# Performance work log

Hardware: AMD Instinct MI355X
Metric: run time of the kernel (lower is better)

## Reference

```python
"""Hybrid bidirectional encoder trunk: 2 layers of Hymba-style parallel head groups.

Each layer: RMSNorm -> one combined input projection whose columns are split between
(A) multi-head latent attention (low-rank q / kv compression, decoupled rotary key) and
(B) grouped-query attention with per-head RMS-normalised q/k; both use 2-D axial rotary
positions over the token grid (row = t // GRID_W, col = t % GRID_W), both are bidirectional
and computed in 128-query blocks. Group outputs are concatenated into one output
projection, then RMSNorm -> squared-ReLU MLP. Final RMSNorm.

Inputs: x_prompt (BATCH, SEQ, D_MODEL), x_sample (DEC_BATCH, DEC_SEQ, D_MODEL), weights.
Outputs: (y_prompt (BATCH, SEQ, D_MODEL), y_sample (DEC_BATCH, DEC_SEQ, D_MODEL)).
"""
import jax, jax.numpy as jnp
from jax import lax
import numpy as np

D_MODEL = 1024
BATCH = 2
SEQ = 16384
DEPTH = 2
DEC_BATCH = 4
DEC_SEQ = 4096

GRID_W = 64
Q_BLOCK = 128
ROPE_THETA = 10000.0
NORM_EPS = 1e-6
MLA_HEADS = 4
MLA_Q_LORA = 384
MLA_KV_LORA = 256
MLA_NOPE = 128
MLA_ROPE = 64
MLA_V = 128
GQA_HEADS = 4
GQA_KV_HEADS = 2
GQA_HEAD_DIM = 128
MIX_WIDTH = MLA_HEADS * MLA_V + GQA_HEADS * GQA_HEAD_DIM
D_FF = 4 * D_MODEL
IN_SPLITS = (MLA_Q_LORA, MLA_KV_LORA, MLA_ROPE,
             GQA_HEADS * GQA_HEAD_DIM, GQA_KV_HEADS * GQA_HEAD_DIM, GQA_KV_HEADS * GQA_HEAD_DIM)
IN_WIDTH = sum(IN_SPLITS)
IN_OFFSETS = [int(o) for o in np.cumsum(IN_SPLITS)[:-1]]


def rmsnorm(x, g):
    x32 = x.astype(jnp.float32)
    y = x32 * lax.rsqrt(jnp.mean(x32 * x32, axis=-1, keepdims=True) + NORM_EPS)
    return (y * g.astype(jnp.float32)).astype(x.dtype)


def rope1d(x, pos):
    d = x.shape[-1]
    freqs = ROPE_THETA ** (-jnp.arange(0, d, 2, dtype=jnp.float32) / d)
    ang = pos.astype(jnp.float32)[:, None] * freqs[None, :]
    cos = jnp.cos(ang)[None, :, None, :]
    sin = jnp.sin(ang)[None, :, None, :]
    x32 = x.astype(jnp.float32)
    x1, x2 = x32[..., : d // 2], x32[..., d // 2:]
    return jnp.concatenate([x1 * cos - x2 * sin, x2 * cos + x1 * sin], axis=-1)


def axial_rope(x, rows):
    half = x.shape[-1] // 2
    row_pos = jnp.repeat(jnp.arange(rows), GRID_W)
    col_pos = jnp.tile(jnp.arange(GRID_W), rows)
    out = jnp.concatenate([rope1d(x[..., :half], row_pos), rope1d(x[..., half:], col_pos)], axis=-1)
    return out.astype(x.dtype)


def block_attention(q, k, v, scale):
    B, S, Hk, G, D = q.shape
    nb = S // Q_BLOCK
    qb = q.reshape(B, nb, Q_BLOCK, Hk, G, D).transpose(1, 0, 2, 3, 4, 5)

    def one_block(qblk):
        s = jnp.einsum('bqhgd,bkhd->bhgqk', qblk, k, preferred_element_type=jnp.float32) * scale
        p = jax.nn.softmax(s, axis=-1).astype(v.dtype)
        return jnp.einsum('bhgqk,bkhd->bqhgd', p, v)

    o = lax.map(one_block, qb)
    return o.transpose(1, 0, 2, 3, 4, 5).reshape(B, S, Hk * G, v.shape[-1])


def encoder_layer(x, attn_norm, w_in, mla_q_norm, w_mla_q_up, mla_kv_norm, w_mla_kv_up,
                  gqa_q_norm, gqa_k_norm, w_out, mlp_norm, w_mlp_up, w_mlp_down):
    B, S, _ = x.shape
    rows = S // GRID_W
    h = rmsnorm(x, attn_norm)
    z = h @ w_in
    cq, ckv, k_rope_raw, qb, kb, vb = jnp.split(z, IN_OFFSETS, axis=-1)

    qa = (rmsnorm(cq, mla_q_norm) @ w_mla_q_up).reshape(B, S, MLA_HEADS, MLA_NOPE + MLA_ROPE)
    qa_nope, qa_rope = qa[..., :MLA_NOPE], axial_rope(qa[..., MLA_NOPE:], rows)
    kva = (rmsnorm(ckv, mla_kv_norm) @ w_mla_kv_up).reshape(B, S, MLA_HEADS, MLA_NOPE + MLA_V)
    ka_nope, va = kva[..., :MLA_NOPE], kva[..., MLA_NOPE:]
    ka_rope = axial_rope(k_rope_raw.reshape(B, S, 1, MLA_ROPE), rows)
    q_a = jnp.concatenate([qa_nope, qa_rope], axis=-1)[:, :, :, None, :]
    k_a = jnp.concatenate([ka_nope, jnp.broadcast_to(ka_rope, (B, S, MLA_HEADS, MLA_ROPE))], axis=-1)
    o_a = block_attention(q_a, k_a, va, (MLA_NOPE + MLA_ROPE) ** -0.5)
    o_a = o_a.reshape(B, S, MLA_HEADS * MLA_V)

    q_b = axial_rope(rmsnorm(qb.reshape(B, S, GQA_HEADS, GQA_HEAD_DIM), gqa_q_norm), rows)
    k_b = axial_rope(rmsnorm(kb.reshape(B, S, GQA_KV_HEADS, GQA_HEAD_DIM), gqa_k_norm), rows)
    v_b = vb.reshape(B, S, GQA_KV_HEADS, GQA_HEAD_DIM)
    q_b = q_b.reshape(B, S, GQA_KV_HEADS, GQA_HEADS // GQA_KV_HEADS, GQA_HEAD_DIM)
    o_b = block_attention(q_b, k_b, v_b, GQA_HEAD_DIM ** -0.5).reshape(B, S, GQA_HEADS * GQA_HEAD_DIM)

    x = x + jnp.concatenate([o_a, o_b], axis=-1) @ w_out

    u = rmsnorm(x, mlp_norm) @ w_mlp_up
    x = x + jnp.square(jax.nn.relu(u)) @ w_mlp_down
    return x


def trunk(x, attn_norm, w_in, mla_q_norm, w_mla_q_up, mla_kv_norm, w_mla_kv_up,
          gqa_q_norm, gqa_k_norm, w_out, mlp_norm, w_mlp_up, w_mlp_down, final_norm):
    for l in range(DEPTH):
        x = encoder_layer(x, attn_norm[l], w_in[l], mla_q_norm[l], w_mla_q_up[l], mla_kv_norm[l],
                          w_mla_kv_up[l], gqa_q_norm[l], gqa_k_norm[l], w_out[l], mlp_norm[l],
                          w_mlp_up[l], w_mlp_down[l])
    return rmsnorm(x, final_norm)


def setup_inputs(seed: int = 0) -> dict:
    key = jax.random.key(seed)
    ks = jax.random.split(key, 16)

    def w(k, shape):
        return jax.random.normal(k, shape, jnp.float32) * (shape[-2] ** -0.5)

    def gain(k, shape):
        return 1.0 + 0.01 * jax.random.normal(k, shape, jnp.float32)

    return {
        "x_prompt": jax.random.normal(ks[0], (BATCH, SEQ, D_MODEL), jnp.float32),
        "x_sample": jax.random.normal(ks[1], (DEC_BATCH, DEC_SEQ, D_MODEL), jnp.float32),
        "attn_norm": gain(ks[2], (DEPTH, D_MODEL)),
        "w_in": w(ks[3], (DEPTH, D_MODEL, IN_WIDTH)),
        "mla_q_norm": gain(ks[4], (DEPTH, MLA_Q_LORA)),
        "w_mla_q_up": w(ks[5], (DEPTH, MLA_Q_LORA, MLA_HEADS * (MLA_NOPE + MLA_ROPE))),
        "mla_kv_norm": gain(ks[6], (DEPTH, MLA_KV_LORA)),
        "w_mla_kv_up": w(ks[7], (DEPTH, MLA_KV_LORA, MLA_HEADS * (MLA_NOPE + MLA_V))),
        "gqa_q_norm": gain(ks[8], (DEPTH, GQA_HEAD_DIM)),
        "gqa_k_norm": gain(ks[9], (DEPTH, GQA_HEAD_DIM)),
        "w_out": w(ks[10], (DEPTH, MIX_WIDTH, D_MODEL)),
        "mlp_norm": gain(ks[11], (DEPTH, D_MODEL)),
        "w_mlp_up": w(ks[12], (DEPTH, D_MODEL, D_FF)),
        "w_mlp_down": w(ks[13], (DEPTH, D_FF, D_MODEL)),
        "final_norm": gain(ks[14], (D_MODEL,)),
    }


def reference(x_prompt, x_sample, attn_norm, w_in, mla_q_norm, w_mla_q_up, mla_kv_norm, w_mla_kv_up,
              gqa_q_norm, gqa_k_norm, w_out, mlp_norm, w_mlp_up, w_mlp_down, final_norm):
    y_prompt = trunk(x_prompt, attn_norm, w_in, mla_q_norm, w_mla_q_up, mla_kv_norm, w_mla_kv_up,
                     gqa_q_norm, gqa_k_norm, w_out, mlp_norm, w_mlp_up, w_mlp_down, final_norm)
    y_sample = trunk(x_sample, attn_norm, w_in, mla_q_norm, w_mla_q_up, mla_kv_norm, w_mla_kv_up,
                     gqa_q_norm, gqa_k_norm, w_out, mlp_norm, w_mlp_up, w_mlp_down, final_norm)
    return (y_prompt, y_sample)
```

## Files before the change

kernel.hip:

```cpp
#include <hip/hip_runtime.h>
#include <hip/hip_cooperative_groups.h>
#include <cstdio>
#include <cstdint>
namespace cg = cooperative_groups;

#ifndef MK_PER_PHASE
#define MK_PER_PHASE 0
#endif

#ifndef REP_ATTN
#define REP_ATTN 1
#endif
#ifndef REP_THIN
#define REP_THIN 1
#endif
#define LAS __attribute__((address_space(3)))
#define GAS __attribute__((address_space(1)))
typedef unsigned short bf16_t;
typedef short bf16x8 __attribute__((ext_vector_type(8)));
typedef short s16x4 __attribute__((ext_vector_type(4)));
typedef float f32x4 __attribute__((ext_vector_type(4)));
typedef float f32x16 __attribute__((ext_vector_type(16)));
typedef unsigned u32x4 __attribute__((ext_vector_type(4)));
typedef unsigned u32x2 __attribute__((ext_vector_type(2)));

constexpr int DM = 1024, T_PROMPT = 2 * 16384, T_SAMPLE = 4 * 4096, T = T_PROMPT + T_SAMPLE;
constexpr int S_PROMPT = 16384, S_SAMPLE = 4096;
constexpr int DEPTH = 2;
constexpr int QLORA = 384, KVLORA = 256, NOPE = 128, ROPE = 64, VD = 128, HD = 128;
constexpr int INW = 1728, INW_PAD = 1792, DFF = 4096;
constexpr int QA_W = 4 * (NOPE + ROPE)  , KVA_W = 4 * (NOPE + VD)  ;
constexpr float EPS = 1e-6f;
constexpr float LOG2_THETA = 13.287712379549449f;
constexpr float INV_2PI = 0.15915494309189535f;

constexpr size_t W_IN = 0, W_Q = W_IN + (size_t)INW_PAD * DM * 2, W_KV = W_Q + (size_t)QA_W * QLORA * 2, W_O = W_KV + (size_t)KVA_W * KVLORA * 2,
                 W_UP = W_O + (size_t)DM * DM * 2, W_DN = W_UP + (size_t)DFF * DM * 2, W_END = W_DN + (size_t)DM * DFF * 2;
constexpr size_t AR = (W_END + 255) / 256 * 256;
constexpr size_t A_Z = AR, A_QA = A_Z, A_KVA = A_QA + (size_t)T * QA_W * 2;
constexpr size_t A_O = A_Z + (size_t)T * INW_PAD * 2, A_H = A_O;
constexpr size_t A_CQN = A_O + (size_t)T * DM * 2, A_CKVN = A_CQN + (size_t)T * QLORA * 2, A_KR = A_CKVN + (size_t)T * KVLORA * 2,
                 A_QB = A_KR + (size_t)T * ROPE * 2, A_KB = A_QB + (size_t)T * 512 * 2, A_VB = A_KB + (size_t)T * 256 * 2, A_END1 = A_VB + (size_t)T * 256 * 2;
constexpr size_t A_H2 = AR, A_U = A_H2 + (size_t)T * DM * 2, A_END2 = A_U + (size_t)T * DFF * 2;
constexpr size_t WS_NEED = A_END1 > A_END2 ? A_END1 : A_END2;
static_assert(A_KVA + (size_t)T * KVA_W * 2 == A_O, "QA|KVA must overlay Z exactly");

constexpr int LDS_XB = 131072;
constexpr int LDS_BYTES = 131072 + 16;
constexpr size_t WS_BAR = (WS_NEED + 255) / 256 * 256, WS_RS = WS_BAR + 16384, WS_RS2 = WS_RS + (size_t)T * 16 * 4, WS_TOTAL = WS_RS2 + (size_t)T * 16 * 4;
constexpr size_t WS_SLOTS = WS_BAR + 3456 * 4;
constexpr int NWAVES = 8;

__device__ __forceinline__ unsigned cvt_pk_bf16(float lo, float hi) { unsigned r; asm volatile("v_cvt_pk_bf16_f32 %0, %1, %2" : "=v"(r) : "v"(lo), "v"(hi)); return r; }
__device__ __forceinline__ bf16_t f2bf(float f) { unsigned u = __float_as_uint(f); u += 0x7FFFu + ((u >> 16) & 1u); return (bf16_t)(u >> 16); }
__device__ __forceinline__ float bf2f(bf16_t b) { return __uint_as_float(((unsigned)b) << 16); }
__device__ __forceinline__ int lane_opaque() { unsigned z = 0u; asm volatile("" : "+v"(z)); return (int)__builtin_amdgcn_mbcnt_hi(~0u, __builtin_amdgcn_mbcnt_lo(~0u, z)); }
__device__ __forceinline__ float shx(float v, int o, int l) { return __int_as_float(__builtin_amdgcn_ds_bpermute((l ^ o) << 2, __float_as_int(v))); }
__device__ __forceinline__ float wave_sum(float v) {
    const int l = lane_opaque();
#pragma unroll
    for (int o = 1; o < 64; o <<= 1) v += shx(v, o, l);
    return v;
}
__device__ __forceinline__ int seq_pos(int tok) { return tok < T_PROMPT ? (tok & (S_PROMPT - 1)) : (tok & (S_SAMPLE - 1)); }
__device__ __forceinline__ void sincos_hw(float ang, float& s, float& c) { const float r = ang * INV_2PI; s = __builtin_amdgcn_sinf(r); c = __builtin_amdgcn_cosf(r); }

namespace pg8 {
constexpr int BM = 256, BK = 64, HALF = 128, HTB = HALF * BK * 2, STAGE_BYTES = 8 * HTB, NXCD = 8, WGM = 8;
__host__ __device__ __forceinline__ int lds_byte(int r, int c) { const int st = (r >> 4) * 2 + (c >> 5), rr = r & 15, cc = c & 31, ob = rr * 64 + cc * 2; return st * 1024 + (ob ^ (((ob >> 9) & 1) << 5)); }
__host__ __device__ __forceinline__ void stage_rc(int b, int& R, int& C) { const int st = b / 1024, sb = b % 1024, swz = sb ^ (((sb >> 9) & 1) << 5); R = (st >> 1) * 16 + swz / 64; C = (st & 1) * 32 + (swz % 64) / 2; }
__host__ __device__ __forceinline__ int perm32(int rho) { const int n = rho >> 4, i = rho & 15; return 8 * (i >> 2) + 4 * n + (i & 3); }
struct Unit { int pm, pn; };
struct Gemm { const bf16_t* A; const bf16_t* Bt; int M, N, K; };
struct StaticOrder {
    int nM, nN, nwg, G, c;
    __device__ void init(int M, int N, int G_, int c_) { nM = M / BM; nN = N / BM; nwg = nM * nN; G = G_; c = c_; }
    __device__ bool next(int i, Unit& u) const {
        const long L = (long)i * G + c; if (L >= nwg) return false;
        int wgid = (int)L; { const int q = nwg / NXCD, r = nwg % NXCD, xcd = wgid % NXCD, off = wgid / NXCD; wgid = (xcd < r ? xcd * (q + 1) : r * (q + 1) + (xcd - r) * q) + off; }
        const int nig = WGM * nN, gid = wgid / nig, fm = gid * WGM, gsz = (nM - fm) < WGM ? (nM - fm) : WGM;
        u.pm = fm + ((wgid % nig) % gsz); u.pn = (wgid % nig) / gsz; return true;
    }
};
template <int ACT  > struct EpiBf16 {
    static constexpr bool PERM = true;
    bf16_t* O; int ldc; const float* rs;
    __device__ __forceinline__ void operator()(const f32x4 (&acc)[2][2][4][2], const Unit& u, int wr, int wc, int fr, int fq) const {
        const int row0 = u.pm * BM + wr * 64 + fr, col0 = u.pn * BM + wc * 32 + 8 * fq;
#pragma unroll
        for (int ai = 0; ai < 2; ++ai)
#pragma unroll
            for (int m = 0; m < 4; ++m) { bf16_t* rowp = O + (size_t)(row0 + ai * HALF + m * 16) * ldc + col0;
                const float sc = rs ? rs[row0 + ai * HALF + m * 16] : 1.f;
#pragma unroll
                for (int bj = 0; bj < 2; ++bj) { f32x4 v0 = acc[ai][bj][m][0] * sc, v1 = acc[ai][bj][m][1] * sc;
                    if (ACT == 1) {
#pragma unroll
                        for (int j = 0; j < 4; ++j) { const float a = fmaxf(v0[j], 0.f), b = fmaxf(v1[j], 0.f); v0[j] = a * a; v1[j] = b * b; } }
                    u32x4 w; w.x = cvt_pk_bf16(v0[0], v0[1]); w.y = cvt_pk_bf16(v0[2], v0[3]); w.z = cvt_pk_bf16(v1[0], v1[1]); w.w = cvt_pk_bf16(v1[2], v1[3]);
                    *(u32x4*)(rowp + bj * HALF) = w; } }
    }
};
struct EpiZ {
    static constexpr bool PERM = true;
    bf16_t* Z; bf16_t* VB; const float* rs; bool vb_direct;
    __device__ __forceinline__ void operator()(const f32x4 (&acc)[2][2][4][2], const Unit& u, int wr, int wc, int fr, int fq) const {
        const int row0 = u.pm * BM + wr * 64 + fr;
#pragma unroll
        for (int bj = 0; bj < 2; ++bj) {
            const int g0 = u.pn * BM + bj * HALF + wc * 32;
            const bool tovb = vb_direct && g0 >= 1472;
            bf16_t* base = tovb ? VB + (g0 - 1472) + 8 * fq : Z + g0 + 8 * fq; const int ld = tovb ? 256 : INW_PAD;
            if (g0 < INW) {
#pragma unroll
                for (int ai = 0; ai < 2; ++ai)
#pragma unroll
                    for (int m = 0; m < 4; ++m) { const float sc = rs ? rs[row0 + ai * HALF + m * 16] : 1.f; const f32x4 v0 = acc[ai][bj][m][0] * sc, v1 = acc[ai][bj][m][1] * sc;
                        u32x4 w; w.x = cvt_pk_bf16(v0[0], v0[1]); w.y = cvt_pk_bf16(v0[2], v0[3]); w.z = cvt_pk_bf16(v1[0], v1[1]); w.w = cvt_pk_bf16(v1[2], v1[3]);
                        *(u32x4*)(base + (size_t)(row0 + ai * HALF + m * 16) * ld) = w; } }
        }
    }
};
struct EpiBf16Norm {
    static constexpr bool PERM = true;
    bf16_t* O; int ldc; unsigned* slots; int mode;
    __device__ __forceinline__ void operator()(const f32x4 (&acc)[2][2][4][2], const Unit& u, int wr, int wc, int fr, int fq) const {
        const int row0 = u.pm * BM + wr * 64 + fr, col0 = u.pn * BM + wc * 32 + 8 * fq; const int ln = lane_opaque();
#pragma unroll
        for (int bj = 0; bj < 2; ++bj) {
            float mx = 0.f;
#pragma unroll
            for (int ai = 0; ai < 2; ++ai)
#pragma unroll
                for (int m = 0; m < 4; ++m) { const f32x4 v0 = acc[ai][bj][m][0], v1 = acc[ai][bj][m][1];
                    float ss = (v0[0] * v0[0] + v0[1] * v0[1]) + (v0[2] * v0[2] + v0[3] * v0[3]) + (v1[0] * v1[0] + v1[1] * v1[1]) + (v1[2] * v1[2] + v1[3] * v1[3]);
                    ss += shx(ss, 16, ln); ss += shx(ss, 32, ln); mx = fmaxf(mx, ss);
                    u32x4 w; w.x = cvt_pk_bf16(v0[0], v0[1]); w.y = cvt_pk_bf16(v0[2], v0[3]); w.z = cvt_pk_bf16(v1[0], v1[1]); w.w = cvt_pk_bf16(v1[2], v1[3]);
                    *(u32x4*)(O + (size_t)(row0 + ai * HALF + m * 16) * ldc + col0 + bj * HALF) = w; }
#pragma unroll
            for (int o = 1; o < 16; o <<= 1) mx = fmaxf(mx, shx(mx, o, ln));
            const int g0 = u.pn * BM + bj * HALF + wc * 32;
            const int slot = mode == 0 ? (g0 / 192) * 6 + (g0 % 192) / 32 : 24 + u.pn * 4 + wc;
            if (fr == 0 && fq == 0 && (mode == 0 || bj == 0)) atomicMax(slots + slot, __float_as_uint(mx));
        }
    }
};
template <bool RES_F32> struct EpiResB16 {
    static constexpr bool PERM = true;
    bf16_t* out; const void* res_lo; const void* res_hi; int split; int ldc;
    const float* st_in;
    float* st_out;
    __device__ __forceinline__ void operator()(const f32x4 (&acc)[2][2][4][2], const Unit& u, int wr, int wc, int fr, int fq) const {
        const int row0 = u.pm * BM + wr * 64 + fr, col0 = u.pn * BM + wc * 32 + 8 * fq;
#pragma unroll
        for (int ai = 0; ai < 2; ++ai)
#pragma unroll
            for (int m = 0; m < 4; ++m) { const int row = row0 + ai * HALF + m * 16; float sc = 1.f;
                if (st_in) { const f32x4* sp = (const f32x4*)(st_in + (size_t)row * 16); const f32x4 a = sp[0], b = sp[1], c = sp[2], d = sp[3];
                    const float ssum = ((a[0] + a[1]) + (a[2] + a[3])) + ((b[0] + b[1]) + (b[2] + b[3])) + ((c[0] + c[1]) + (c[2] + c[3])) + ((d[0] + d[1]) + (d[2] + d[3]));
                    sc = 1.f / (ssum * (1.f / 1024.f) + 1e-6f); }
                float ssq = 0.f;
#pragma unroll
                for (int bj = 0; bj < 2; ++bj) { f32x4 v0 = acc[ai][bj][m][0] * sc, v1 = acc[ai][bj][m][1] * sc;
                    if constexpr (RES_F32) { const float* rp = (row < split ? (const float*)res_lo + (size_t)row * ldc : (const float*)res_hi + (size_t)(row - split) * ldc) + col0 + bj * HALF;
                        v0 += *(const f32x4*)rp; v1 += *(const f32x4*)(rp + 4); }
                    else { const u32x4 r = *(const u32x4*)((const bf16_t*)res_lo + (size_t)row * ldc + col0 + bj * HALF);
                        v0[0] += __uint_as_float(r.x << 16); v0[1] += __uint_as_float(r.x & 0xffff0000u); v0[2] += __uint_as_float(r.y << 16); v0[3] += __uint_as_float(r.y & 0xffff0000u);
                        v1[0] += __uint_as_float(r.z << 16); v1[1] += __uint_as_float(r.z & 0xffff0000u); v1[2] += __uint_as_float(r.w << 16); v1[3] += __uint_as_float(r.w & 0xffff0000u); }
                    u32x4 w; w.x = cvt_pk_bf16(v0[0], v0[1]); w.y = cvt_pk_bf16(v0[2], v0[3]); w.z = cvt_pk_bf16(v1[0], v1[1]); w.w = cvt_pk_bf16(v1[2], v1[3]);
                    *(u32x4*)(out + (size_t)row * ldc + col0 + bj * HALF) = w;
                    ssq += ((v0[0] * v0[0] + v0[1] * v0[1]) + (v0[2] * v0[2] + v0[3] * v0[3])) + ((v1[0] * v1[0] + v1[1] * v1[1]) + (v1[2] * v1[2] + v1[3] * v1[3])); }
                if (st_out) { const int ln = lane_opaque(); ssq += shx(ssq, 16, ln); ssq += shx(ssq, 32, ln);
                    if (fq == 0) st_out[(size_t)row * 16 + u.pn * 4 + wc] = ssq; } }
    }
};
struct EpiResF32 {
    static constexpr bool PERM = false;
    float* C; const float* res_lo; const float* res_hi; int split; int ldc;
    __device__ __forceinline__ void operator()(const f32x4 (&acc)[2][2][4][2], const Unit& u, int wr, int wc, int fr, int fq) const {
        const int row0 = u.pm * BM + wr * 64 + fr, col0 = u.pn * BM + wc * 32 + 4 * fq;
#pragma unroll
        for (int ai = 0; ai < 2; ++ai)
#pragma unroll
            for (int m = 0; m < 4; ++m) { const int row = row0 + ai * HALF + m * 16;
                const float* rp = (row < split ? res_lo + (size_t)row * ldc : res_hi + (size_t)(row - split) * ldc) + col0;
                float* rowp = C + (size_t)row * ldc + col0;
#pragma unroll
                for (int bj = 0; bj < 2; ++bj)
#pragma unroll
                    for (int n = 0; n < 2; ++n) { const f32x4 r = *(const f32x4*)(rp + bj * HALF + n * 16); *(f32x4*)(rowp + bj * HALF + n * 16) = acc[ai][bj][m][n] + r; } }
    }
};
template <class Epi, class Sched>
__device__ __forceinline__ void gemm_phase(LAS unsigned char* lds, const Gemm g, const Sched& S, const Epi& E) {
    int tid_ = threadIdx.x; asm volatile("" : "+v"(tid_));
    const int tid = tid_, wid = __builtin_amdgcn_readfirstlane(tid >> 6), lane = tid & 63, wr = wid >> 2, wc = wid & 3, fr = lane & 15, fq = lane >> 4;
    const int K = g.K, nt = K / BK;
    unsigned voffA[2], voffB[2];
#pragma unroll
    for (int i = 0; i < 2; ++i) { int R, C; stage_rc(tid * 16 + i * 8192, R, C); const int Rb = Epi::PERM ? ((R & ~31) + perm32(R & 31)) : R;
        voffA[i] = (unsigned)(R * K + C) * 2u; voffB[i] = (unsigned)(Rb * K + C) * 2u; }
    const size_t kstep = (size_t)(BK * 2);
    const size_t hstep = (size_t)HALF * K * 2;
    const size_t tstep = 2 * hstep;
    const unsigned ldsw = (unsigned)wid * 1024u;
    const int aoff = lds_byte(wr * 64 + fr, fq * 8), boff = lds_byte(wc * 32 + fr, fq * 8);
#define PG8_SA(b, h) (((b) * 2 + (h)) * HTB)
#define PG8_SB(b, h) ((4 + (b) * 2 + (h)) * HTB)
#define PG8_STAGE(bufoff, gbase, voff) do { _Pragma("unroll") for (int _i = 0; _i < 2; ++_i) \
        __builtin_amdgcn_global_load_lds((const unsigned*)((const char*)(gbase) + (voff)[_i]), (LAS unsigned*)(lds + (bufoff) + ldsw + _i * 8192), 16, 0, 0); } while (0)
#define PG8_LDA(dst, b, h) do { _Pragma("unroll") for (int m = 0; m < 4; ++m) _Pragma("unroll") for (int k = 0; k < 2; ++k) dst[m][k] = *(const LAS bf16x8*)(lds + PG8_SA(b, h) + aoff + m * 2048 + k * 1024); } while (0)
#define PG8_LDB(dst, b, h) do { _Pragma("unroll") for (int n = 0; n < 2; ++n) _Pragma("unroll") for (int k = 0; k < 2; ++k) dst[n][k] = *(const LAS bf16x8*)(lds + PG8_SB(b, h) + boff + n * 2048 + k * 1024); } while (0)
#define PG8_MMA(ai, bj, At, Bt) do { __builtin_amdgcn_s_setprio(1); _Pragma("unroll") for (int m = 0; m < 4; ++m) _Pragma("unroll") for (int n = 0; n < 2; ++n) _Pragma("unroll") for (int k = 0; k < 2; ++k) \
        acc[ai][bj][m][n] = __builtin_amdgcn_mfma_f32_16x16x32_bf16(Bt[n][k], At[m][k], acc[ai][bj][m][n], 0, 0, 0); __builtin_amdgcn_s_setprio(0); } while (0)
#define PG8_WAIT_V(n) asm volatile("s_waitcnt vmcnt(" #n ")" ::: "memory")
#define PG8_WAIT_L(n) asm volatile("s_waitcnt lgkmcnt(" #n ")" ::: "memory")
#define PG8_BAR __builtin_amdgcn_s_barrier()
#define PG8_SCHED __builtin_amdgcn_sched_barrier(0)
    Unit cur, nxt; int ui = 0;
    if (!S.next(0, cur)) return;
    f32x4 acc[2][2][4][2];
#pragma unroll
    for (int a = 0; a < 2; ++a)
#pragma unroll
        for (int b = 0; b < 2; ++b)
#pragma unroll
            for (int m = 0; m < 4; ++m)
#pragma unroll
                for (int n = 0; n < 2; ++n) acc[a][b][m][n] = (f32x4){0.f, 0.f, 0.f, 0.f};
    bf16x8 At[4][2], B0[2][2], B1[2][2];
    const char* cA = (const char*)g.A + (size_t)cur.pm * tstep; const char* cB = (const char*)g.Bt + (size_t)cur.pn * tstep;
    PG8_STAGE(PG8_SB(0, 0), cB, voffB); PG8_STAGE(PG8_SB(0, 1), cB + hstep, voffB); PG8_STAGE(PG8_SA(0, 0), cA, voffA); PG8_STAGE(PG8_SA(0, 1), cA + hstep, voffA);
    if (wr == 1) PG8_BAR;
    PG8_WAIT_V(2); PG8_BAR;
    PG8_STAGE(PG8_SB(1, 0), cB + kstep, voffB); PG8_STAGE(PG8_SA(1, 0), cA + kstep, voffA); PG8_STAGE(PG8_SB(1, 1), cB + hstep + kstep, voffB);
    PG8_WAIT_V(6); PG8_BAR;
    for (;;) {
        const bool has_next = S.next(ui + 1, nxt);
        const char* nA = has_next ? (const char*)g.A + (size_t)nxt.pm * tstep : cA; const char* nB = has_next ? (const char*)g.Bt + (size_t)nxt.pn * tstep : cB;
        for (int t = 0; t < nt; t += 2) {
            const bool last = (t == nt - 2);
            const char* a1 = cA + (size_t)(t + 1) * kstep;
            const char* a2 = last ? nA : cA + (size_t)(t + 2) * kstep; const char* b2 = last ? nB : cB + (size_t)(t + 2) * kstep;
            const char* a3 = a2 + kstep; const char* b3 = b2 + kstep;
            PG8_LDB(B0, 0, 0); PG8_LDB(B1, 0, 1); PG8_SCHED; PG8_LDA(At, 0, 0); PG8_STAGE(PG8_SA(1, 1), a1 + hstep, voffA);
            PG8_WAIT_V(8); PG8_WAIT_L(0); PG8_BAR; PG8_MMA(0, 0, At, B0); PG8_MMA(0, 1, At, B1); PG8_BAR; PG8_SCHED;
            PG8_LDA(At, 0, 1); PG8_STAGE(PG8_SB(0, 0), b2, voffB); PG8_STAGE(PG8_SB(0, 1), b2 + hstep, voffB); PG8_STAGE(PG8_SA(0, 0), a2, voffA);
            PG8_WAIT_V(8); PG8_WAIT_L(0); PG8_BAR; PG8_MMA(1, 0, At, B0); PG8_MMA(1, 1, At, B1); PG8_BAR; PG8_SCHED;
            PG8_LDB(B0, 1, 0); PG8_LDB(B1, 1, 1); PG8_SCHED; PG8_LDA(At, 1, 0); PG8_STAGE(PG8_SA(0, 1), a2 + hstep, voffA);
            PG8_WAIT_V(8); PG8_WAIT_L(0); PG8_BAR; PG8_MMA(0, 0, At, B0); PG8_MMA(0, 1, At, B1); PG8_BAR; PG8_SCHED;
            PG8_LDA(At, 1, 1); PG8_STAGE(PG8_SB(1, 0), b3, voffB); PG8_STAGE(PG8_SB(1, 1), b3 + hstep, voffB); PG8_STAGE(PG8_SA(1, 0), a3, voffA);
            PG8_WAIT_V(8); PG8_WAIT_L(0); PG8_BAR; PG8_MMA(1, 0, At, B0); PG8_MMA(1, 1, At, B1); PG8_BAR; PG8_SCHED;
        }
        if (wr == 0) PG8_BAR;
        E(acc, cur, wr, wc, fr, fq);
        if (!has_next) break;
#pragma unroll
        for (int a = 0; a < 2; ++a)
#pragma unroll
            for (int b = 0; b < 2; ++b)
#pragma unroll
                for (int m = 0; m < 4; ++m)
#pragma unroll
                    for (int n = 0; n < 2; ++n) acc[a][b][m][n] = (f32x4){0.f, 0.f, 0.f, 0.f};
        cur = nxt; cA = nA; cB = nB; ++ui;
        if (wr == 1) PG8_BAR;
    }
    PG8_WAIT_V(0);
    PG8_BAR;
#undef PG8_SA
#undef PG8_SB
#undef PG8_STAGE
#undef PG8_LDA
#undef PG8_LDB
#undef PG8_MMA
#undef PG8_WAIT_V
#undef PG8_WAIT_L
#undef PG8_BAR
#undef PG8_SCHED
}
}

namespace att {
constexpr int NW = 8, QBLK = 32, KVBLK = 64;
constexpr float THR = 8.f;
#define SBAR() __builtin_amdgcn_sched_barrier(0)
__device__ __forceinline__ int crow(int r, int hi) { return (r & 3) + 8 * (r >> 2) + 4 * hi; }

template <int DQK> struct Cfg {
    static constexpr float SCALE = DQK == 192 ? 0.07216878364870323f : 0.08838834764831845f;
    static constexpr int KROW = DQK * 2;
    static constexpr size_t SHM_V = KVBLK * 128 * 2, SHM_K = (size_t)KVBLK * DQK * 2;
    static constexpr size_t SHM_TOTAL = 2 * SHM_V + 2 * SHM_K + NW * 64 * 4;
};
template <int DQK> __device__ __forceinline__ int kswz(int row, int colB) {
    if constexpr (DQK == 128) return row * 256 + (colB ^ ((row & 15) << 4));
    else return row * (DQK * 2) + (colB ^ (((row >> 1) & 7) << 4));
}

constexpr float THRL = THR * 1.4426950408889634f;
template <int MODE>
__device__ __forceinline__ void partialSM(f32x16& p0, f32x16& p1, float& m_reg, float& alpha) {
    constexpr bool FIRST = MODE == 1;
    if constexpr (MODE == 2) { alpha = 1.f;
#pragma unroll
        for (int r = 0; r < 16; ++r) p0[r] = __builtin_amdgcn_exp2f(p0[r]);
        return; }
    float pmax = p0[0];
#pragma unroll
    for (int r = 1; r < 16; ++r) pmax = fmaxf(pmax, p0[r]);
#pragma unroll
    for (int r = 0; r < 16; ++r) pmax = fmaxf(pmax, p1[r]);
    { auto rr = __builtin_amdgcn_permlane32_swap(__float_as_uint(pmax), __float_as_uint(pmax), false, false);
      pmax = fmaxf(__uint_as_float(rr[0]), __uint_as_float(rr[1])); }
    if constexpr (FIRST) {
        m_reg = pmax; alpha = 1.f;
#pragma unroll
        for (int r = 0; r < 16; ++r) { p0[r] -= pmax; p1[r] -= pmax; }
    } else {
        if (__builtin_expect(__all(pmax <= THRL), 1)) { alpha = 1.f; }
        else { const float d = fmaxf(pmax, 0.f); alpha = __builtin_amdgcn_exp2f(-d); m_reg += d;
#pragma unroll
            for (int r = 0; r < 16; ++r) { p0[r] -= d; p1[r] -= d; } }
    }
#pragma unroll
    for (int r = 0; r < 16; ++r) p0[r] = __builtin_amdgcn_exp2f(p0[r]);
}
__device__ __forceinline__ void finishSM(f32x16& p0, f32x16& p1, float alpha, float& l_reg, bf16x8& pa0, bf16x8& pa1, bf16x8& pa2, bf16x8& pa3) {
#pragma unroll
    for (int r = 0; r < 16; ++r) p1[r] = __builtin_amdgcn_exp2f(p1[r]);
    float ps = 0;
#pragma unroll
    for (int r = 0; r < 16; ++r) ps += p0[r];
#pragma unroll
    for (int r = 0; r < 16; ++r) ps += p1[r];
    { auto rr = __builtin_amdgcn_permlane32_swap(__float_as_uint(ps), __float_as_uint(ps), false, false);
      ps = __uint_as_float(rr[0]) + __uint_as_float(rr[1]); }
    l_reg = l_reg * alpha + ps;
#define PK4(P, BASE, OUT) do { u32x4 w = {cvt_pk_bf16(P[BASE + 0], P[BASE + 1]), cvt_pk_bf16(P[BASE + 2], P[BASE + 3]), cvt_pk_bf16(P[BASE + 4], P[BASE + 5]), cvt_pk_bf16(P[BASE + 6], P[BASE + 7])}; \
    OUT = *reinterpret_cast<bf16x8*>(&w); } while (0)
    PK4(p0, 0, pa0); PK4(p0, 8, pa1); PK4(p1, 0, pa2); PK4(p1, 8, pa3);
#undef PK4
}
template <int DQK, bool ZINIT, bool QREG = false>
__device__ __forceinline__ void qkt(f32x16& p0, f32x16& p1, const char* Ks, const bf16x8* qr, const char* qrl, int r32, int hi, float negm) {
    if constexpr (!ZINIT) {
#pragma unroll
        for (int r = 0; r < 16; ++r) { p0[r] = negm; p1[r] = negm; } }
#pragma unroll
    for (int d0 = 0; d0 < 8; ++d0) { const int cb = (d0 * 16 + hi * 8) * 2;
        bf16x8 b0 = *reinterpret_cast<const bf16x8*>(Ks + kswz<DQK>(r32, cb));
        bf16x8 b1 = *reinterpret_cast<const bf16x8*>(Ks + kswz<DQK>(32 + r32, cb));
        if (ZINIT && d0 == 0) { p0 = __builtin_amdgcn_mfma_f32_32x32x16_bf16(b0, qr[d0], f32x16{}, 0, 0, 0);
                                p1 = __builtin_amdgcn_mfma_f32_32x32x16_bf16(b1, qr[d0], f32x16{}, 0, 0, 0); }
        else { p0 = __builtin_amdgcn_mfma_f32_32x32x16_bf16(b0, qr[d0], p0, 0, 0, 0);
               p1 = __builtin_amdgcn_mfma_f32_32x32x16_bf16(b1, qr[d0], p1, 0, 0, 0); }
    }
    if constexpr (DQK == 192) {
#pragma unroll
        for (int d0 = 8; d0 < 12; ++d0) { const int cb = (d0 * 16 + hi * 8) * 2;
            bf16x8 b0 = *reinterpret_cast<const bf16x8*>(Ks + kswz<DQK>(r32, cb));
            bf16x8 b1 = *reinterpret_cast<const bf16x8*>(Ks + kswz<DQK>(32 + r32, cb));
            bf16x8 q; if constexpr (QREG) q = qr[d0]; else q = *reinterpret_cast<const bf16x8*>(qrl + (d0 - 8) * 1024);
            p0 = __builtin_amdgcn_mfma_f32_32x32x16_bf16(b0, q, p0, 0, 0, 0);
            p1 = __builtin_amdgcn_mfma_f32_32x32x16_bf16(b1, q, p1, 0, 0, 0); }
    }
}
__device__ __forceinline__ int v_st(int k, int c) { const int kk = k; return ((kk >> 3) * 4 + (c >> 5)) * 512 + ((kk & 7) * 32 + (c & 31)) * 2; }
__device__ __forceinline__ int v_rd_base(int lane) { return ((lane & 3) << 3) | (((lane >> 2) & 3) << 6) | (((lane >> 4) & 1) << 5) | (((lane >> 5) & 1) << 8); }
constexpr int v_rd_off(int d0, int ks, int half) { return d0 * 512 + ks * 4096 + half * 2048; }
template <int OFF> __device__ __forceinline__ s16x4 tr_read(int vb) {
    s16x4 r; asm volatile("ds_read_b64_tr_b16 %0, %1 offset:%2" : "=&v"(r) : "v"(vb), "i"(OFF) : "memory"); return r;
}
template <int D0> __device__ __forceinline__ void pv_one(f32x16& od, int vb, bf16x8 pa0, bf16x8 pa1, bf16x8 pa2, bf16x8 pa3) {
    const s16x4 l0 = tr_read<v_rd_off(D0, 0, 0)>(vb), h0 = tr_read<v_rd_off(D0, 0, 1)>(vb), l1 = tr_read<v_rd_off(D0, 1, 0)>(vb), h1 = tr_read<v_rd_off(D0, 1, 1)>(vb);
    const s16x4 l2 = tr_read<v_rd_off(D0, 2, 0)>(vb), h2 = tr_read<v_rd_off(D0, 2, 1)>(vb), l3 = tr_read<v_rd_off(D0, 3, 0)>(vb), h3 = tr_read<v_rd_off(D0, 3, 1)>(vb);
    asm volatile("s_waitcnt lgkmcnt(0)" ::: "memory"); SBAR();
#define PK(L, H) (bf16x8){L[0], L[1], L[2], L[3], H[0], H[1], H[2], H[3]}
    od = __builtin_amdgcn_mfma_f32_32x32x16_bf16(pa0, PK(l0, h0), od, 0, 0, 0);
    od = __builtin_amdgcn_mfma_f32_32x32x16_bf16(pa1, PK(l1, h1), od, 0, 0, 0);
    od = __builtin_amdgcn_mfma_f32_32x32x16_bf16(pa2, PK(l2, h2), od, 0, 0, 0);
    od = __builtin_amdgcn_mfma_f32_32x32x16_bf16(pa3, PK(l3, h3), od, 0, 0, 0);
#undef PK
}
__device__ __forceinline__ void pv_d0(f32x16* o, int vb, bf16x8 pa0, bf16x8 pa1, bf16x8 pa2, bf16x8 pa3) {
    pv_one<0>(o[0], vb, pa0, pa1, pa2, pa3); pv_one<1>(o[1], vb, pa0, pa1, pa2, pa3); pv_one<2>(o[2], vb, pa0, pa1, pa2, pa3); pv_one<3>(o[3], vb, pa0, pa1, pa2, pa3);
}

template <int LDO>
__device__ __forceinline__ void epilogue(const f32x16 (&o)[4], bf16_t* __restrict__ Ob, char* wsbase) {
    int tid_ = threadIdx.x; asm volatile("" : "+v"(tid_));
    const int wid = tid_ >> 6, lane = tid_ & 63, r32 = lane & 31, hi = lane >> 5;
    const float* li_l = (const float*)wsbase + wid * 64;
    float rli[16];
#pragma unroll
    for (int r = 0; r < 16; ++r) rli[r] = __builtin_amdgcn_rcpf(li_l[crow(r, hi)]);
    GAS bf16_t* Ow = (GAS bf16_t*)Ob + (long)(wid * QBLK) * LDO;
#pragma unroll
    for (int r = 0; r < 16; ++r) { const int orow = crow(r, hi);
#pragma unroll
        for (int d0 = 0; d0 < 4; ++d0) Ow[(long)orow * LDO + d0 * 32 + r32] = f2bf(o[d0][r] * rli[r]); }
}
template <int DQK, int LDQ, int LDK, int LDV, int LDO, int SDEPTH, bool NOMAX = false>
__device__ __forceinline__ void attn_body(const bf16_t* __restrict__ Qb_, const bf16_t* __restrict__ Kh_, const bf16_t* __restrict__ Krh_, const bf16_t* __restrict__ Vh_,
                                          bf16_t* __restrict__ Ob, int seq, int qpos0, char* lds) {
    using C = Cfg<DQK>;
    const GAS bf16_t* Qb = (const GAS bf16_t*)Qb_; const GAS bf16_t* Kh = (const GAS bf16_t*)Kh_; const GAS bf16_t* Krh = (const GAS bf16_t*)Krh_; const GAS bf16_t* Vh = (const GAS bf16_t*)Vh_;
    constexpr size_t SHM_V = C::SHM_V, SHM_K = C::SHM_K;
    constexpr bool HASR = DQK == 192;
    constexpr bool QREG = HASR && NOMAX;
    int tid_ = threadIdx.x; asm volatile("" : "+v"(tid_));
    const int tid = tid_, wid = tid >> 6, lane = tid & 63, r32 = lane & 31, hi = lane >> 5;
    char* V_lds = lds; char* K_lds = lds + 2 * SHM_V;
    float* ws = (float*)(lds + 2 * SHM_V + 2 * SHM_K) + wid * 64; float* li_l = ws; float* al_l = ws + 32;
    float m_reg = 0.f, l_reg = 0; f32x16 o[4] = {}; bf16x8 qr[QREG ? 12 : 8];
    const GAS bf16_t* Qw = Qb + (long)(wid * QBLK + r32) * LDQ + hi * 8;
    constexpr float QC = C::SCALE * 1.4426950408889634f;
#pragma unroll
    for (int d0 = 0; d0 < 8; ++d0) { const bf16x8 q = *(const GAS bf16x8*)(Qw + d0 * 16);
        u32x4 w; w.x = cvt_pk_bf16(bf2f((bf16_t)q[0]) * QC, bf2f((bf16_t)q[1]) * QC); w.y = cvt_pk_bf16(bf2f((bf16_t)q[2]) * QC, bf2f((bf16_t)q[3]) * QC);
        w.z = cvt_pk_bf16(bf2f((bf16_t)q[4]) * QC, bf2f((bf16_t)q[5]) * QC); w.w = cvt_pk_bf16(bf2f((bf16_t)q[6]) * QC, bf2f((bf16_t)q[7]) * QC);
        qr[d0] = *reinterpret_cast<bf16x8*>(&w); }
    char* qrl = lds + 2 * SHM_V + 2 * SHM_K + NW * 64 * 4 + (wid * 4 * 64 + lane) * 16;
    if constexpr (HASR) {
        const int s = qpos0 + wid * QBLK + r32; const float prow = (float)(s >> 6), pcol = (float)(s & 63);
        const bf16x8 q8 = *(const GAS bf16x8*)(Qw + 128), q9 = *(const GAS bf16x8*)(Qw + 144),
                     q10 = *(const GAS bf16x8*)(Qw + 160), q11 = *(const GAS bf16x8*)(Qw + 176);
        float a1[8], a2[8], b1[8], b2[8];
#pragma unroll
        for (int e = 0; e < 8; ++e) { const float f = __builtin_amdgcn_exp2f(-(float)(hi * 8 + e) * (LOG2_THETA / 16.f));
            float sn, cs; sincos_hw(prow * f, sn, cs);
            float x1 = bf2f((bf16_t)q8[e]) * QC, x2 = bf2f((bf16_t)q9[e]) * QC; a1[e] = x1 * cs - x2 * sn; a2[e] = x2 * cs + x1 * sn;
            sincos_hw(pcol * f, sn, cs);
            x1 = bf2f((bf16_t)q10[e]) * QC; x2 = bf2f((bf16_t)q11[e]) * QC; b1[e] = x1 * cs - x2 * sn; b2[e] = x2 * cs + x1 * sn; }
        const u32x4 w0 = (u32x4){cvt_pk_bf16(a1[0], a1[1]), cvt_pk_bf16(a1[2], a1[3]), cvt_pk_bf16(a1[4], a1[5]), cvt_pk_bf16(a1[6], a1[7])};
        const u32x4 w1 = (u32x4){cvt_pk_bf16(a2[0], a2[1]), cvt_pk_bf16(a2[2], a2[3]), cvt_pk_bf16(a2[4], a2[5]), cvt_pk_bf16(a2[6], a2[7])};
        const u32x4 w2 = (u32x4){cvt_pk_bf16(b1[0], b1[1]), cvt_pk_bf16(b1[2], b1[3]), cvt_pk_bf16(b1[4], b1[5]), cvt_pk_bf16(b1[6], b1[7])};
        const u32x4 w3 = (u32x4){cvt_pk_bf16(b2[0], b2[1]), cvt_pk_bf16(b2[2], b2[3]), cvt_pk_bf16(b2[4], b2[5]), cvt_pk_bf16(b2[6], b2[7])};
        if constexpr (QREG) { qr[QREG ? 8 : 0] = *reinterpret_cast<const bf16x8*>(&w0); qr[QREG ? 9 : 0] = *reinterpret_cast<const bf16x8*>(&w1);
                              qr[QREG ? 10 : 0] = *reinterpret_cast<const bf16x8*>(&w2); qr[QREG ? 11 : 0] = *reinterpret_cast<const bf16x8*>(&w3); }
        else { *(u32x4*)(qrl) = w0; *(u32x4*)(qrl + 1024) = w1; *(u32x4*)(qrl + 2048) = w2; *(u32x4*)(qrl + 3072) = w3; }
    }
    const int sr = tid >> 4, sc = (tid & 15) * 8, vst0 = v_st(sr, sc), vst1 = v_st(32 + sr, sc);
    const int rr_ = tid >> 3, rc_ = (tid & 7) * 8;
    const int vb0 = (int)(uintptr_t)V_lds + v_rd_base(lane);
    struct { bf16x8 vs0, vs1, ks0, ks1, kr; } sr_[SDEPTH];
#define SLOAD(i, k0) do { sr_[i].vs0 = *(const GAS bf16x8*)(&Vh[(long)((k0) + sr) * LDV + sc]); sr_[i].vs1 = *(const GAS bf16x8*)(&Vh[(long)((k0) + 32 + sr) * LDV + sc]); \
    sr_[i].ks0 = *(const GAS bf16x8*)(&Kh[(long)((k0) + sr) * LDK + sc]); sr_[i].ks1 = *(const GAS bf16x8*)(&Kh[(long)((k0) + 32 + sr) * LDK + sc]); \
    if constexpr (HASR) sr_[i].kr = *(const GAS bf16x8*)(&Krh[(long)((k0) + rr_) * 64 + rc_]); } while (0)
#define SWRITE(b, i) do { *(bf16x8*)(V_lds + (b) * SHM_V + vst0) = sr_[i].vs0;          \
    *(bf16x8*)(V_lds + (b) * SHM_V + vst1) = sr_[i].vs1; const int kc = sc * 2;               \
    *(bf16x8*)(K_lds + (b) * SHM_K + kswz<DQK>(sr, kc)) = sr_[i].ks0;                       \
    *(bf16x8*)(K_lds + (b) * SHM_K + kswz<DQK>(32 + sr, kc)) = sr_[i].ks1;                  \
    if constexpr (HASR) *(bf16x8*)(K_lds + (b) * SHM_K + kswz<DQK>(rr_, 256 + rc_ * 2)) = sr_[i].kr; } while (0)
#define SWAIT() do { if constexpr (SDEPTH == 2) { if constexpr (HASR) asm volatile("s_waitcnt vmcnt(5)" ::: "memory"); else asm volatile("s_waitcnt vmcnt(4)" ::: "memory"); } \
    else asm volatile("s_waitcnt vmcnt(0)" ::: "memory"); } while (0)
#define RESC(a) do { if constexpr (!NOMAX) if (__any((a) < 1.f)) { if (hi == 0) al_l[r32] = (a); asm volatile("s_waitcnt lgkmcnt(0)" ::: "memory"); \
    _Pragma("unroll") for (int d = 0; d < 4; ++d) _Pragma("unroll") for (int r = 0; r < 16; ++r) o[d][r] *= al_l[crow(r, hi)]; } } while (0)
    f32x16 pA0, pA1, pB0, pB1; float alA, alB; bf16x8 pa0, pa1, pa2, pa3; const int NT = seq / KVBLK;
    constexpr int SE = 0, SO = SDEPTH - 1;
    SLOAD(SE, 0); asm volatile("s_waitcnt vmcnt(0)" ::: "memory"); SWRITE(0, SE); __syncthreads();
    qkt<DQK, NOMAX, QREG>(pA0, pA1, K_lds, qr, qrl, r32, hi, 0.f); partialSM<NOMAX ? 2 : 1>(pA0, pA1, m_reg, alA);
    SLOAD(SO, KVBLK); if constexpr (SDEPTH == 2) { if (2 < NT) SLOAD(SE, 2 * KVBLK); }
    SWAIT(); SWRITE(1, SO); __syncthreads();
    for (int j = 1; j + 1 < NT; j += 2) {
        SBAR(); qkt<DQK, NOMAX, QREG>(pB0, pB1, K_lds + SHM_K, qr, qrl, r32, hi, -m_reg);
        finishSM(pA0, pA1, alA, l_reg, pa0, pa1, pa2, pa3); SBAR();
        SLOAD(SO, (j + SDEPTH) * KVBLK); SBAR();
        pv_d0(o, vb0, pa0, pa1, pa2, pa3); partialSM<NOMAX ? 2 : 0>(pB0, pB1, m_reg, alB);
        __syncthreads(); SWAIT(); SWRITE(0, SE);
        RESC(alB); __syncthreads();
        SBAR(); qkt<DQK, NOMAX, QREG>(pA0, pA1, K_lds, qr, qrl, r32, hi, -m_reg);
        finishSM(pB0, pB1, alB, l_reg, pa0, pa1, pa2, pa3); SBAR();
        if (SDEPTH == 1 || j + 3 < NT) SLOAD(SE, (j + 1 + SDEPTH) * KVBLK); SBAR();
        pv_d0(o, vb0 + (int)SHM_V, pa0, pa1, pa2, pa3); partialSM<NOMAX ? 2 : 0>(pA0, pA1, m_reg, alA);
        __syncthreads(); SWAIT(); SWRITE(1, SO);
        RESC(alA); __syncthreads();
    }
    SBAR(); qkt<DQK, NOMAX, QREG>(pB0, pB1, K_lds + SHM_K, qr, qrl, r32, hi, -m_reg);
    finishSM(pA0, pA1, alA, l_reg, pa0, pa1, pa2, pa3); SBAR();
    pv_d0(o, vb0, pa0, pa1, pa2, pa3); partialSM<NOMAX ? 2 : 0>(pB0, pB1, m_reg, alB);
    __syncthreads(); RESC(alB);
    finishSM(pB0, pB1, alB, l_reg, pa0, pa1, pa2, pa3); SBAR();
    pv_d0(o, vb0 + (int)SHM_V, pa0, pa1, pa2, pa3);
    if (hi == 0) li_l[r32] = l_reg; asm volatile("s_waitcnt lgkmcnt(0)" ::: "memory");
    epilogue<LDO>(o, Ob, lds + 2 * SHM_V + 2 * SHM_K);
    asm volatile("s_waitcnt vmcnt(0)" ::: "memory");
    __syncthreads();
#undef SLOAD
#undef SWRITE
#undef SWAIT
#undef RESC
}
#if 0
    float rli[16];
#pragma unroll
    for (int r = 0; r < 16; ++r) rli[r] = __builtin_amdgcn_rcpf(li_l[crow(r, hi)]);
    bf16_t* Ow = Ob + (long)(wid * QBLK) * LDO;
#pragma unroll
    for (int r = 0; r < 16; ++r) { const int orow = crow(r, hi);
#pragma unroll
        for (int d0 = 0; d0 < 4; ++d0) Ow[(long)orow * LDO + d0 * 32 + r32] = f2bf(o[d0][r] * rli[r]); }
    asm volatile("s_waitcnt vmcnt(0)" ::: "memory");
    __syncthreads();
#endif
}

#define XB_TMO      128
#define XB_XCNT(j)  (256  + 64 * (j))
#define XB_XSUB(j)  (1280 + 64 * (j))
#define XB_XGEN(j)  (2304 + 64 * (j))
#define XB_TOP      3328
#define XB_TOPGEN   3392
#define XCD_BAR_WORDS 3456
#define XB_SPIN_CAP (1u << 22)
__device__ __forceinline__ unsigned xb_ld(unsigned* p)              { return __hip_atomic_load(p, __ATOMIC_RELAXED, __HIP_MEMORY_SCOPE_AGENT); }
__device__ __forceinline__ unsigned xb_add(unsigned* p, unsigned v) { return __hip_atomic_fetch_add(p, v, __ATOMIC_RELAXED, __HIP_MEMORY_SCOPE_AGENT); }
__device__ __forceinline__ unsigned xb_xcc_id() { return (unsigned)__builtin_amdgcn_s_getreg((3 << 11) | 20) & 0xFu; }
#define XB_SPIN(cond, bar) do { unsigned _sp = 0; while (cond) { __builtin_amdgcn_s_sleep(1); \
    if ((++_sp & 255u) == 0u) { if (xb_ld(&(bar)[XB_TMO])) break; if (_sp > XB_SPIN_CAP) { atomicAdd(&(bar)[XB_TMO], 1u); break; } } } } while (0)
struct XcdBarrier { unsigned* bar; unsigned x; volatile LAS unsigned* st; };
__device__ __forceinline__ XcdBarrier xcd_barrier_post(unsigned* bar, volatile LAS unsigned* st) {
    XcdBarrier b; b.bar = bar; b.x = xb_xcc_id(); b.st = st;
    if (threadIdx.x == 0) (void)xb_add(&bar[XB_XCNT(b.x)], 1u);
    return b;
}
__device__ __forceinline__ void xcd_barrier_complete(unsigned* bar, unsigned x, unsigned& nloc, unsigned& nx) {
    const unsigned G = gridDim.x * gridDim.y * gridDim.z;
    unsigned sum, cnt, mine, sp = 0u;
    for (;;) {
        sum = 0u; cnt = 0u; mine = 0u;
#pragma unroll
        for (unsigned j = 0; j < 16; ++j) { const unsigned c = xb_ld(&bar[XB_XCNT(j)]); sum += c; cnt += (c > 0u) ? 1u : 0u; mine = (j == x) ? c : mine; }
        if (sum == G) break;
        __builtin_amdgcn_s_sleep(1);
        if ((++sp & 255u) == 0u) { if (xb_ld(&bar[XB_TMO])) break; if (sp > XB_SPIN_CAP) { atomicAdd(&bar[XB_TMO], 1u); break; } }
    }
    nloc = mine > 0u ? mine : 1u; nx = cnt > 0u ? cnt : 1u;
}
__device__ __forceinline__ void xcd_barrier(const XcdBarrier& b) {
    asm volatile("s_waitcnt vmcnt(0)" ::: "memory");
    __syncthreads();
    if (threadIdx.x == 0) {
        unsigned* bar = b.bar; asm volatile("" : "+s"(bar));
        __builtin_amdgcn_s_waitcnt(0);
        unsigned nloc = b.st[0], nx = b.st[1];
        if (nloc == 0u) { xcd_barrier_complete(bar, b.x, nloc, nx); b.st[0] = nloc; b.st[1] = nx; }
        const unsigned old = xb_add(&bar[XB_XSUB(b.x)], 1u);
        const unsigned gen = old / nloc;
        if (old + 1u == (gen + 1u) * nloc) {
            __builtin_amdgcn_fence(__ATOMIC_RELEASE, "agent");
            asm volatile("s_waitcnt vmcnt(0)" ::: "memory");
            const unsigned og = xb_add(&bar[XB_TOP], 1u);
            const unsigned tg = og / nx;
            if (og + 1u == (tg + 1u) * nx) xb_add(&bar[XB_TOPGEN], 1u);
            else XB_SPIN(xb_ld(&bar[XB_TOPGEN]) == tg, bar);
            __builtin_amdgcn_fence(__ATOMIC_ACQUIRE, "agent");
            xb_add(&bar[XB_XGEN(b.x)], 1u);
            asm volatile("s_waitcnt vmcnt(0)" ::: "memory");
        } else {
            XB_SPIN(xb_ld(&bar[XB_XGEN(b.x)]) == gen, bar);
            __builtin_amdgcn_fence(__ATOMIC_ACQUIRE, "agent");
            asm volatile("s_waitcnt vmcnt(0)" ::: "memory");
        }
    }
    __syncthreads();
}

struct Params {
    const float* in[15];
    float* out;
    unsigned char* ws;
    int ph_lo, ph_hi;
};

__device__ __forceinline__ void transpose_item(const float* W, int K, int N, bf16_t* WT, LAS float* scr, int item, int lane, const float* gain = nullptr) {
    const int nblk = N / 32, kb = item / nblk, nb = item % nblk, k0 = 64 * kb, n0 = 32 * nb;
#pragma unroll 8
    for (int i = 0; i < 32; ++i) { const int kk = 2 * i + (lane >> 5); scr[kk * 33 + (lane & 31)] = W[(size_t)(k0 + kk) * N + n0 + (lane & 31)]; }
    asm volatile("s_waitcnt lgkmcnt(0)" ::: "memory");
    const int c = lane & 7;
    f32x4 g0 = {1.f, 1.f, 1.f, 1.f}, g1 = g0;
    if (gain) { g0 = *(const f32x4*)(gain + k0 + 8 * c); g1 = *(const f32x4*)(gain + k0 + 8 * c + 4); }
#pragma unroll
    for (int j = 0; j < 4; ++j) { const int n = (lane >> 3) + 8 * j; const LAS float* s = scr + (8 * c) * 33 + n;
        u32x4 o; o.x = cvt_pk_bf16(s[0 * 33] * g0[0], s[1 * 33] * g0[1]); o.y = cvt_pk_bf16(s[2 * 33] * g0[2], s[3 * 33] * g0[3]); o.z = cvt_pk_bf16(s[4 * 33] * g1[0], s[5 * 33] * g1[1]); o.w = cvt_pk_bf16(s[6 * 33] * g1[2], s[7 * 33] * g1[3]);
        *(u32x4*)(WT + (size_t)(n0 + n) * K + k0 + 8 * c) = o; }
    asm volatile("s_waitcnt lgkmcnt(0)" ::: "memory");
}

__device__ __forceinline__ void phase_weights(const Params& p, int layer, LAS unsigned char* lds, int gw, int NGW, int wave, int lane) {
    LAS float* scr = (LAS float*)(lds + wave * 8704);
    size_t wz_ = 0; asm volatile("" : "+s"(wz_)); unsigned char* ws = p.ws + wz_;
    const float* w_in = p.in[3] + (size_t)layer * DM * INW;
    const float* w_q = p.in[5] + (size_t)layer * QLORA * QA_W;
    const float* w_kv = p.in[7] + (size_t)layer * KVLORA * KVA_W;
    const float* w_o = p.in[10] + (size_t)layer * DM * DM;
    const float* w_up = p.in[12] + (size_t)layer * DM * DFF;
    const float* w_dn = p.in[13] + (size_t)layer * DFF * DM;
    constexpr int I_IN = (DM / 64) * (INW / 32), I_Q = (QLORA / 64) * (QA_W / 32), I_KV = (KVLORA / 64) * (KVA_W / 32), I_O = (DM / 64) * (DM / 32),
                  I_UP = (DM / 64) * (DFF / 32), I_DN = (DFF / 64) * (DM / 32), NITEMS = I_IN + I_Q + I_KV + I_O + I_UP + I_DN;
    for (int it = gw; it < NITEMS; it += NGW) {
        int r = it;
        if (r < I_IN) { transpose_item(w_in, DM, INW, (bf16_t*)(ws + W_IN), scr, r, lane, layer == 0 ? nullptr : p.in[2] + layer * DM); continue; } r -= I_IN;
        if (r < I_Q) { transpose_item(w_q, QLORA, QA_W, (bf16_t*)(ws + W_Q), scr, r, lane); continue; } r -= I_Q;
        if (r < I_KV) { transpose_item(w_kv, KVLORA, KVA_W, (bf16_t*)(ws + W_KV), scr, r, lane); continue; } r -= I_KV;
        if (r < I_O) { transpose_item(w_o, DM, DM, (bf16_t*)(ws + W_O), scr, r, lane); continue; } r -= I_O;
        if (r < I_UP) { transpose_item(w_up, DM, DFF, (bf16_t*)(ws + W_UP), scr, r, lane, p.in[11] + layer * DM); continue; } r -= I_UP;
        transpose_item(w_dn, DFF, DM, (bf16_t*)(ws + W_DN), scr, r, lane);
    }
    u32x4* pad = (u32x4*)(ws + W_IN + (size_t)INW * DM * 2);
    unsigned zz = 0u; asm volatile("" : "+v"(zz));
    for (int i = gw * 64 + lane; i < 64 * DM * 2 / 16; i += NGW * 64) pad[i] = (u32x4){zz, zz, zz, zz};
}

__device__ __forceinline__ void ld8f(const bf16_t* p, float (&v)[8]) {
    const u32x4 w = *(const u32x4*)p;
    v[0] = __uint_as_float(w.x << 16); v[1] = __uint_as_float(w.x & 0xffff0000u); v[2] = __uint_as_float(w.y << 16); v[3] = __uint_as_float(w.y & 0xffff0000u);
    v[4] = __uint_as_float(w.z << 16); v[5] = __uint_as_float(w.z & 0xffff0000u); v[6] = __uint_as_float(w.w << 16); v[7] = __uint_as_float(w.w & 0xffff0000u);
}
__device__ __forceinline__ void st8f(bf16_t* p, const float (&v)[8]) {
    u32x4 w; w.x = cvt_pk_bf16(v[0], v[1]); w.y = cvt_pk_bf16(v[2], v[3]); w.z = cvt_pk_bf16(v[4], v[5]); w.w = cvt_pk_bf16(v[6], v[7]); *(u32x4*)p = w;
}
__device__ __forceinline__ void rms_row_to_bf16(const float* xrow, const f32x4 (&g)[4], bf16_t* orow, int lane) {
    const f32x4* xr = (const f32x4*)xrow + lane;
    f32x4 v[4]; float s = 0.f;
#pragma unroll
    for (int j = 0; j < 4; ++j) { v[j] = xr[64 * j]; s += (v[j].x * v[j].x + v[j].y * v[j].y) + (v[j].z * v[j].z + v[j].w * v[j].w); }
    const float rstd = 1.f / sqrtf(wave_sum(s) * (1.f / DM) + EPS);
    u32x2* o8 = (u32x2*)orow + lane;
#pragma unroll
    for (int j = 0; j < 4; ++j) { u32x2 w; w.x = cvt_pk_bf16(v[j].x * rstd * g[j].x, v[j].y * rstd * g[j].y); w.y = cvt_pk_bf16(v[j].z * rstd * g[j].z, v[j].w * rstd * g[j].w); o8[64 * j] = w; }
}
__device__ __forceinline__ void phase_norm(const float* x_lo, const float* x_hi, const float* gain, bf16_t* H, int gw, int NGW, int lane) {
    f32x4 g[4];
#pragma unroll
    for (int j = 0; j < 4; ++j) g[j] = ((const f32x4*)gain)[lane + 64 * j];
    for (int m = gw; m < T; m += NGW) {
        const float* xr = m < T_PROMPT ? x_lo + (size_t)m * DM : x_hi + (size_t)(m - T_PROMPT) * DM;
        rms_row_to_bf16(xr, g, H + (size_t)m * DM, lane);
    }
}
__device__ __forceinline__ void phase_norm_b16(const bf16_t* Xb, const float* gain, bf16_t* H, int gw, int NGW, int lane) {
    f32x4 g[4];
#pragma unroll
    for (int j = 0; j < 2; ++j) { g[2 * j] = *(const f32x4*)(gain + 512 * j + 8 * lane); g[2 * j + 1] = *(const f32x4*)(gain + 512 * j + 8 * lane + 4); }
    for (int m = gw; m < T; m += NGW) {
        float v[2][8]; float s = 0.f;
#pragma unroll
        for (int j = 0; j < 2; ++j) { ld8f(Xb + (size_t)m * DM + 512 * j + 8 * lane, v[j]);
#pragma unroll
            for (int e = 0; e < 8; ++e) s += v[j][e] * v[j][e]; }
        const float rstd = 1.f / sqrtf(wave_sum(s) * (1.f / DM) + EPS);
#pragma unroll
        for (int j = 0; j < 2; ++j) {
#pragma unroll
            for (int e = 0; e < 8; ++e) v[j][e] *= rstd * g[2 * j + (e >> 2)][e & 3];
            st8f(H + (size_t)m * DM + 512 * j + 8 * lane, v[j]); }
    }
}
__device__ __forceinline__ void phase_rowstats(const bf16_t* Xb, float* RS, int gw, int NGW, int lane) {
    for (int m = gw; m < T; m += NGW) {
        float v[2][8]; float s = 0.f;
#pragma unroll
        for (int j = 0; j < 2; ++j) { ld8f(Xb + (size_t)m * DM + 512 * j + 8 * lane, v[j]);
#pragma unroll
            for (int e = 0; e < 8; ++e) s += v[j][e] * v[j][e]; }
        const float rstd = 1.f / sqrtf(wave_sum(s) * (1.f / DM) + EPS);
        if (lane == 0) RS[m] = rstd;
    }
}
__device__ __forceinline__ void phase_final_norm_b16(const bf16_t* Xb, float* out, const float* gain, int gw, int NGW, int lane) {
    f32x4 g[4];
#pragma unroll
    for (int j = 0; j < 2; ++j) { g[2 * j] = *(const f32x4*)(gain + 512 * j + 8 * lane); g[2 * j + 1] = *(const f32x4*)(gain + 512 * j + 8 * lane + 4); }
    for (int m = gw; m < T; m += NGW) {
        float v[2][8]; float s = 0.f;
#pragma unroll
        for (int j = 0; j < 2; ++j) { ld8f(Xb + (size_t)m * DM + 512 * j + 8 * lane, v[j]);
#pragma unroll
            for (int e = 0; e < 8; ++e) s += v[j][e] * v[j][e]; }
        const float rstd = 1.f / sqrtf(wave_sum(s) * (1.f / DM) + EPS);
#pragma unroll
        for (int j = 0; j < 2; ++j) { float* o = out + (size_t)m * DM + 512 * j + 8 * lane;
            *(f32x4*)o = (f32x4){v[j][0], v[j][1], v[j][2], v[j][3]} * rstd * g[2 * j];
            *(f32x4*)(o + 4) = (f32x4){v[j][4], v[j][5], v[j][6], v[j][7]} * rstd * g[2 * j + 1]; }
    }
}
__device__ __forceinline__ void phase_final_norm(float* X, const float* gain, int gw, int NGW, int lane) {
    f32x4 g[4];
#pragma unroll
    for (int j = 0; j < 4; ++j) g[j] = ((const f32x4*)gain)[lane + 64 * j];
    for (int m = gw; m < T; m += NGW) {
        f32x4* xr = (f32x4*)(X + (size_t)m * DM) + lane;
        f32x4 v[4]; float s = 0.f;
#pragma unroll
        for (int j = 0; j < 4; ++j) { v[j] = xr[64 * j]; s += (v[j].x * v[j].x + v[j].y * v[j].y) + (v[j].z * v[j].z + v[j].w * v[j].w); }
        const float rstd = 1.f / sqrtf(wave_sum(s) * (1.f / DM) + EPS);
#pragma unroll
        for (int j = 0; j < 4; ++j) xr[64 * j] = v[j] * rstd * g[j];
    }
}

__device__ __forceinline__ float sum8lanes(float v) { const int l = lane_opaque(); v += shx(v, 1, l); v += shx(v, 2, l); v += shx(v, 4, l); return v; }
__device__ __forceinline__ void head_norm_rope(const bf16_t* za, const float* g, bf16_t* out, int sl, const float (&sr)[8], const float (&cr)[8], const float (&sc)[8], const float (&cc)[8], float rs) {
    float a[8], b[8], ga[8], gb[8]; ld8f(za, a); ld8f(za + 64, b);
#pragma unroll
    for (int e = 0; e < 8; ++e) { a[e] *= rs; b[e] *= rs; }
    *(f32x4*)&ga[0] = *(const f32x4*)(g + 8 * sl); *(f32x4*)&ga[4] = *(const f32x4*)(g + 8 * sl + 4);
    *(f32x4*)&gb[0] = *(const f32x4*)(g + 64 + 8 * sl); *(f32x4*)&gb[4] = *(const f32x4*)(g + 64 + 8 * sl + 4);
    float ss = 0.f;
#pragma unroll
    for (int e = 0; e < 8; ++e) ss += a[e] * a[e] + b[e] * b[e];
    const float rstd = 1.f / sqrtf(sum8lanes(ss) * (1.f / HD) + EPS);
    const bool second = sl >= 4; const int ln = lane_opaque();
#pragma unroll
    for (int e = 0; e < 8; ++e) { const float xa = a[e] * rstd * ga[e], xb = b[e] * rstd * gb[e];
        const float ya = shx(xa, 4, ln), yb = shx(xb, 4, ln);
        a[e] = second ? (xa * cr[e] + ya * sr[e]) : (xa * cr[e] - ya * sr[e]);
        b[e] = second ? (xb * cc[e] + yb * sc[e]) : (xb * cc[e] - yb * sc[e]); }
    st8f(out, a); st8f(out + 64, b);
}
__device__ __forceinline__ void phase_post(const Params& p, int layer, int gw, int NGW, int lane) {
    size_t wz_ = 0; asm volatile("" : "+s"(wz_)); unsigned char* ws = p.ws + wz_;
    const bf16_t* Z = (const bf16_t*)(ws + A_Z);
    bf16_t* CQN = (bf16_t*)(ws + A_CQN); bf16_t* CKVN = (bf16_t*)(ws + A_CKVN); bf16_t* KR = (bf16_t*)(ws + A_KR);
    bf16_t* QB = (bf16_t*)(ws + A_QB); bf16_t* KB = (bf16_t*)(ws + A_KB); bf16_t* VB = (bf16_t*)(ws + A_VB);
    const float* gq = p.in[4] + layer * QLORA; const float* gkv = p.in[6] + layer * KVLORA;
    const float* gbq = p.in[8] + layer * HD; const float* gbk = p.in[9] + layer * HD;
    const int sl = lane & 7, tw = lane >> 3;
    float f64[8], f32_[8];
#pragma unroll
    for (int e = 0; e < 8; ++e) { f64[e] = __builtin_amdgcn_exp2f(-(float)(8 * (sl & 3) + e) * (LOG2_THETA / 32.f));
                                  f32_[e] = __builtin_amdgcn_exp2f(-(float)(8 * (sl & 1) + e) * (LOG2_THETA / 16.f)); }
    float krmax = 0.f;
    for (int grp = gw; grp < T / 8; grp += NGW) {
        const int tok = grp * 8 + tw;
        const bf16_t* z = Z + (size_t)tok * INW_PAD + 8 * sl;
        const int s = seq_pos(tok); const float prow = (float)(s >> 6), pcol = (float)(s & 63);
        float rs = 1.f;
        if (layer > 0) { const float* sp = (const float*)(ws + WS_RS2) + (size_t)tok * 16 + 2 * sl; rs = 1.f / sqrtf(sum8lanes(sp[0] + sp[1]) * (1.f / DM) + EPS); }
        { float v[6][8]; float ss = 0.f;
#pragma unroll
          for (int c = 0; c < 6; ++c) { ld8f(z + 64 * c, v[c]);
#pragma unroll
              for (int e = 0; e < 8; ++e) { v[c][e] *= rs; ss += v[c][e] * v[c][e]; } }
          const float rstd = 1.f / sqrtf(sum8lanes(ss) * (1.f / QLORA) + EPS);
#pragma unroll
          for (int c = 0; c < 6; ++c) { float g[8]; *(f32x4*)&g[0] = *(const f32x4*)(gq + 64 * c + 8 * sl); *(f32x4*)&g[4] = *(const f32x4*)(gq + 64 * c + 8 * sl + 4);
#pragma unroll
              for (int e = 0; e < 8; ++e) v[c][e] *= rstd * g[e];
              st8f(CQN + (size_t)tok * QLORA + 64 * c + 8 * sl, v[c]); } }
        { float v[4][8]; float ss = 0.f;
#pragma unroll
          for (int c = 0; c < 4; ++c) { ld8f(z + 64 * (6 + c), v[c]);
#pragma unroll
              for (int e = 0; e < 8; ++e) { v[c][e] *= rs; ss += v[c][e] * v[c][e]; } }
          const float rstd = 1.f / sqrtf(sum8lanes(ss) * (1.f / KVLORA) + EPS);
#pragma unroll
          for (int c = 0; c < 4; ++c) { float g[8]; *(f32x4*)&g[0] = *(const f32x4*)(gkv + 64 * c + 8 * sl); *(f32x4*)&g[4] = *(const f32x4*)(gkv + 64 * c + 8 * sl + 4);
#pragma unroll
              for (int e = 0; e < 8; ++e) v[c][e] *= rstd * g[e];
              st8f(CKVN + (size_t)tok * KVLORA + 64 * c + 8 * sl, v[c]); } }
        { float x[8]; ld8f(z + 640, x);
#pragma unroll
          for (int e = 0; e < 8; ++e) x[e] *= rs;
          const float pos = sl < 4 ? prow : pcol; const bool second = (sl & 2) != 0; const int lnk = lane_opaque();
#pragma unroll
          for (int e = 0; e < 8; ++e) { float sn, cs; sincos_hw(pos * f32_[e], sn, cs); const float y = shx(x[e], 2, lnk);
              x[e] = second ? (x[e] * cs + y * sn) : (x[e] * cs - y * sn); }
          st8f(KR + (size_t)tok * ROPE + 8 * sl, x);
          float ss = 0.f;
#pragma unroll
          for (int e = 0; e < 8; ++e) ss += x[e] * x[e];
          krmax = fmaxf(krmax, sum8lanes(ss)); }
        { float sr[8], cr[8], sc[8], cc[8];
#pragma unroll
          for (int e = 0; e < 8; ++e) { sincos_hw(prow * f64[e], sr[e], cr[e]); sincos_hw(pcol * f64[e], sc[e], cc[e]); }
#pragma unroll
          for (int h = 0; h < 4; ++h) head_norm_rope(z + 704 + 128 * h, gbq, QB + (size_t)tok * 512 + 128 * h + 8 * sl, sl, sr, cr, sc, cc, rs);
#pragma unroll
          for (int h = 0; h < 2; ++h) head_norm_rope(z + 1216 + 128 * h, gbk, KB + (size_t)tok * 256 + 128 * h + 8 * sl, sl, sr, cr, sc, cc, rs); }
        if (layer > 0) {
#pragma unroll
            for (int c = 0; c < 4; ++c) { float x[8]; ld8f(z + 1472 + 64 * c, x);
#pragma unroll
                for (int e = 0; e < 8; ++e) x[e] *= rs;
                st8f(VB + (size_t)tok * 256 + 64 * c + 8 * sl, x); } }
    }
    { const int ln = lane_opaque(); krmax = fmaxf(krmax, shx(krmax, 8, ln)); krmax = fmaxf(krmax, shx(krmax, 16, ln)); krmax = fmaxf(krmax, shx(krmax, 32, ln)); }
    if (lane == 0) atomicMax((unsigned*)(ws + WS_SLOTS) + 64 * layer + 40, __float_as_uint(krmax));
}

#ifndef ATT_SD_MLA
#define ATT_SD_MLA 1
#endif
#ifndef ATT_SD_GQA
#define ATT_SD_GQA 2
#endif
__device__ __forceinline__ void phase_attn(const Params& p, int layer, char* lds, int G, int bid) {
    size_t wz_ = 0; asm volatile("" : "+s"(wz_)); unsigned char* ws = p.ws + wz_;
    const bf16_t* QA = (const bf16_t*)(ws + A_QA); const bf16_t* KVA = (const bf16_t*)(ws + A_KVA); const bf16_t* KR = (const bf16_t*)(ws + A_KR);
    const bf16_t* QB = (const bf16_t*)(ws + A_QB); const bf16_t* KB = (const bf16_t*)(ws + A_KB); const bf16_t* VB = (const bf16_t*)(ws + A_VB);
    bf16_t* O = (bf16_t*)(ws + A_O);
    bool gqa_nomax;
    { int tid_ = threadIdx.x; asm volatile("" : "+v"(tid_)); const int lane = tid_ & 63; const float* gq = p.in[8] + layer * HD; const float* gk = p.in[9] + layer * HD;
      float mq = fmaxf(fabsf(gq[lane]), fabsf(gq[64 + lane])), mk = fmaxf(fabsf(gk[lane]), fabsf(gk[64 + lane]));
#pragma unroll
      for (int o = 1; o < 64; o <<= 1) { mq = fmaxf(mq, shx(mq, o, lane)); mk = fmaxf(mk, shx(mk, o, lane)); }
      const float bound = 16.33f * 1.02f * mq * mk;
      gqa_nomax = __builtin_amdgcn_readfirstlane((int)(bound < 40.f)) != 0; }
    unsigned mla_nomax = 0u;
    { const unsigned* sl_ = (const unsigned*)(ws + WS_SLOTS) + 64 * layer;
      const float kr = __uint_as_float(__hip_atomic_load(sl_ + 40, __ATOMIC_RELAXED, __HIP_MEMORY_SCOPE_AGENT));
#pragma unroll
      for (int h = 0; h < 4; ++h) { float sq = 0.f, sk = kr;
#pragma unroll
          for (int g = 0; g < 6; ++g) sq += __uint_as_float(__hip_atomic_load(sl_ + h * 6 + g, __ATOMIC_RELAXED, __HIP_MEMORY_SCOPE_AGENT));
#pragma unroll
          for (int g = 0; g < 4; ++g) sk += __uint_as_float(__hip_atomic_load(sl_ + 24 + h * 4 + g, __ATOMIC_RELAXED, __HIP_MEMORY_SCOPE_AGENT));
          const float bound = 0.07216878364870323f * 1.4426950408889634f * 1.03f * sqrtf(sq * sk);
          if (bound < 80.f) mla_nomax |= 1u << h; }
      mla_nomax = (unsigned)__builtin_amdgcn_readfirstlane((int)mla_nomax); }
    for (int v = bid; v < 256; v += G) {
        const int xcd = v & 7, slot = v >> 3;
        for (int it = 0; it < 6; ++it) {
            const bool prompt = it < 4; const bool mla = prompt ? (it < 2) : (it == 4);
            int b, h, qb, seq; size_t tok0;
            if (prompt) { b = xcd >> 2; h = xcd & 3; qb = 2 * slot + (it & 1); seq = S_PROMPT; tok0 = (size_t)b * S_PROMPT; }
            else { const int combo = 2 * xcd + (slot >> 4); b = combo >> 2; h = combo & 3; qb = slot & 15; seq = S_SAMPLE; tok0 = (size_t)T_PROMPT + (size_t)b * S_SAMPLE; }
            const size_t i0 = tok0 + (size_t)qb * 256;
#ifndef NO_MLA
            if (mla) { if ((mla_nomax >> h) & 1u) att::attn_body<192, QA_W, KVA_W, KVA_W, DM, ATT_SD_MLA, true>(QA + i0 * QA_W + h * 192, KVA + tok0 * KVA_W + h * 256, KR + tok0 * ROPE, KVA + tok0 * KVA_W + h * 256 + 128,
                                                                    O + i0 * DM + h * 128, seq, qb * 256, lds);
                       else att::attn_body<192, QA_W, KVA_W, KVA_W, DM, ATT_SD_MLA, false>(QA + i0 * QA_W + h * 192, KVA + tok0 * KVA_W + h * 256, KR + tok0 * ROPE, KVA + tok0 * KVA_W + h * 256 + 128,
                                                                    O + i0 * DM + h * 128, seq, qb * 256, lds); }
#endif
#ifndef NO_GQA
            if (!mla) { if (gqa_nomax) att::attn_body<128, 512, 256, 256, DM, ATT_SD_GQA, true>(QB + i0 * 512 + h * 128, KB + tok0 * 256 + (h >> 1) * 128, nullptr, VB + tok0 * 256 + (h >> 1) * 128,
                                                                O + i0 * DM + 512 + h * 128, seq, qb * 256, lds);
                        else att::attn_body<128, 512, 256, 256, DM, ATT_SD_GQA, false>(QB + i0 * 512 + h * 128, KB + tok0 * 256 + (h >> 1) * 128, nullptr, VB + tok0 * 256 + (h >> 1) * 128,
                                                                O + i0 * DM + 512 + h * 128, seq, qb * 256, lds); }
#endif
        }
    }
}

constexpr int PH_PER_LAYER = 9, N_PHASES = DEPTH * PH_PER_LAYER + 1;

__global__ void __launch_bounds__(NWAVES * 64, 2) hymba_fwd(Params p) {
    extern __shared__ __attribute__((aligned(16))) unsigned char lds_raw[];
    LAS unsigned char* lds = (LAS unsigned char*)lds_raw;
    const int G = gridDim.x, bid = blockIdx.x, NGW = G * NWAVES;
#define FRESH() int tid_ = threadIdx.x; asm volatile("" : "+v"(tid_)); const int lane = tid_ & 63, wave = __builtin_amdgcn_readfirstlane(tid_ >> 6), gw = bid * NWAVES + wave; (void)lane; (void)gw
    const int lo = p.ph_lo, hi = p.ph_hi;
#define WSP() size_t wz_ = 0; asm volatile("" : "+s"(wz_)); unsigned char* ws = p.ws + wz_
#if MK_PER_PHASE
#define GRID_SYNC() do {} while (0)
#else
    cg::grid_group grid = cg::this_grid();
    volatile LAS unsigned* xbst = (volatile LAS unsigned*)(lds + LDS_XB);
    if (threadIdx.x < 4) xbst[threadIdx.x] = 0u;
    __syncthreads();
    XcdBarrier xbar = xcd_barrier_post((unsigned*)(p.ws + WS_BAR), xbst);
    bool first_sync = true;
#define GRID_SYNC() do { if (first_sync) { grid.sync(); first_sync = false; } else xcd_barrier(xbar); } while (0)
#endif
#ifdef TESTPH
#define IN(k) ((k) == TESTPH)
#else
#define IN(k) (lo <= (k) && (k) < hi)
#endif
#define SEAM(k) do { if (IN((k) + 1)) GRID_SYNC(); } while (0)
    const float* x_prompt = p.in[0]; const float* x_sample = p.in[1];
    float* X = p.out;


#ifdef TESTPH
#pragma unroll
#endif
    for (int layer = 0; layer < DEPTH; ++layer) {
        const int pb = layer * PH_PER_LAYER;
        if (IN(pb + 0)) {
            FRESH(); WSP();
            for (int rep = 0; rep < REP_THIN; ++rep) {
#ifndef NO_WT
            phase_weights(p, layer, lds, gw, NGW, wave, lane);
#endif
            if (layer == 0) phase_norm(x_prompt, x_sample, p.in[2] + layer * DM, (bf16_t*)(ws + A_H), gw, NGW, lane);
            __syncthreads();
            }
            SEAM(pb + 0);
        }
        if (IN(pb + 1)) {
            WSP();
            pg8::Gemm g{layer == 0 ? (const bf16_t*)(ws + A_H) : (const bf16_t*)X, (const bf16_t*)(ws + W_IN), T, INW_PAD, DM}; pg8::StaticOrder S; S.init(T, INW_PAD, G, bid);
            pg8::EpiZ E{(bf16_t*)(ws + A_Z), (bf16_t*)(ws + A_VB), nullptr, layer == 0};
#ifndef NO_GEMM
            pg8::gemm_phase(lds, g, S, E);
#endif
            SEAM(pb + 1);
        }
        if (IN(pb + 2)) {
            FRESH();
#ifndef NO_POST
            for (int rep = 0; rep < REP_THIN; ++rep) phase_post(p, layer, gw, NGW, lane);
#endif
            SEAM(pb + 2); }
        if (IN(pb + 3)) {
            WSP();
            { pg8::Gemm g{(const bf16_t*)(ws + A_CQN), (const bf16_t*)(ws + W_Q), T, QA_W, QLORA}; pg8::StaticOrder S; S.init(T, QA_W, G, bid);
              pg8::EpiBf16Norm E{(bf16_t*)(ws + A_QA), QA_W, (unsigned*)(ws + WS_SLOTS) + 64 * layer, 0};
#ifndef NO_GEMM
              pg8::gemm_phase(lds, g, S, E);
#endif
            }
            { pg8::Gemm g{(const bf16_t*)(ws + A_CKVN), (const bf16_t*)(ws + W_KV), T, KVA_W, KVLORA}; pg8::StaticOrder S; S.init(T, KVA_W, G, bid);
              pg8::EpiBf16Norm E{(bf16_t*)(ws + A_KVA), KVA_W, (unsigned*)(ws + WS_SLOTS) + 64 * layer, 1};
#ifndef NO_GEMM
              pg8::gemm_phase(lds, g, S, E);
#endif
            }
            SEAM(pb + 3);
        }
        if (IN(pb + 4)) {
#ifndef NO_ATTN
            for (int rep = 0; rep < REP_ATTN; ++rep) phase_attn(p, layer, (char*)lds_raw, G, bid);
#endif
            SEAM(pb + 4); }
        if (IN(pb + 5)) {
            WSP();
            pg8::Gemm g{(const bf16_t*)(ws + A_O), (const bf16_t*)(ws + W_O), T, DM, DM}; pg8::StaticOrder S; S.init(T, DM, G, bid);
            if (layer == 0) { pg8::EpiResB16<true> E{(bf16_t*)X, x_prompt, x_sample, T_PROMPT, DM, nullptr, (float*)(ws + WS_RS)}; pg8::gemm_phase(lds, g, S, E); }
            else { pg8::EpiResB16<false> E{(bf16_t*)X, X, nullptr, 0, DM, nullptr, (float*)(ws + WS_RS)}; pg8::gemm_phase(lds, g, S, E); }
            SEAM(pb + 5);
        }
        if (IN(pb + 7)) {
            WSP();
            pg8::Gemm g{(const bf16_t*)X, (const bf16_t*)(ws + W_UP), T, DFF, DM}; pg8::StaticOrder S; S.init(T, DFF, G, bid);
            pg8::EpiBf16<1> E{(bf16_t*)(ws + A_U), DFF, nullptr};
#ifndef NO_GEMM
            pg8::gemm_phase(lds, g, S, E);
#endif
            SEAM(pb + 7);
        }
        if (IN(pb + 8)) {
            WSP();
            pg8::Gemm g{(const bf16_t*)(ws + A_U), (const bf16_t*)(ws + W_DN), T, DM, DFF}; pg8::StaticOrder S; S.init(T, DM, G, bid);
            pg8::EpiResB16<false> E{layer == DEPTH - 1 ? (bf16_t*)(ws + A_H2) : (bf16_t*)X, X, nullptr, 0, DM, (const float*)(ws + WS_RS), layer == DEPTH - 1 ? nullptr : (float*)(ws + WS_RS2)};
#ifndef NO_GEMM
            pg8::gemm_phase(lds, g, S, E);
#endif
            SEAM(pb + 8);
        }
    }
    if (IN(N_PHASES - 1)) { FRESH(); WSP(); phase_final_norm_b16((const bf16_t*)(ws + A_H2), X, p.in[14], gw, NGW, lane); }
#undef IN
#undef SEAM
#undef GRID_SYNC
}

extern "C" void kernel_launch(void* const* d_in, const int* in_sizes, int n_in, void* d_out, int out_size, void* d_ws, size_t ws_size, hipStream_t stream) {
    static int grid = 0;
    if (grid == 0) {
        if (n_in != 15 || out_size != T * DM || ws_size < WS_TOTAL) {
            fprintf(stderr, "kernel_launch: shape mismatch: n_in %d out %d ws %zu (need %zu)\n", n_in, out_size, ws_size, (size_t)WS_TOTAL); grid = -1; return; }
        int dev = 0, cus = 0, per_cu = 0;
        if (hipGetDevice(&dev) != hipSuccess || hipDeviceGetAttribute(&cus, hipDeviceAttributeMultiprocessorCount, dev) != hipSuccess) { fprintf(stderr, "kernel_launch: device query failed\n"); grid = -1; return; }
        if (hipFuncSetAttribute((const void*)hymba_fwd, hipFuncAttributeMaxDynamicSharedMemorySize, LDS_BYTES) != hipSuccess) { fprintf(stderr, "kernel_launch: hipFuncSetAttribute failed\n"); grid = -1; return; }
        if (hipOccupancyMaxActiveBlocksPerMultiprocessor(&per_cu, (const void*)hymba_fwd, NWAVES * 64, LDS_BYTES) != hipSuccess || per_cu < 1) {
            fprintf(stderr, "kernel_launch: occupancy query reports %d workgroups per CU\n", per_cu); per_cu = 1; }
        (void)hipGetLastError();
        grid = cus;
        if (grid > 256) grid = 256;
    }
    if (grid < 0) return;
    Params p{};
    for (int i = 0; i < 15; ++i) p.in[i] = (const float*)d_in[i];
    p.out = (float*)d_out; p.ws = (unsigned char*)d_ws;
#if !MK_PER_PHASE
    if (hipMemsetAsync((char*)d_ws + WS_BAR, 0, 16384, stream) != hipSuccess) { fprintf(stderr, "kernel_launch: memset of the barrier words failed\n"); return; }
#endif
#if MK_PER_PHASE
    for (int ph = 0; ph < N_PHASES; ++ph) {
        p.ph_lo = ph; p.ph_hi = ph + 1;
        hipLaunchKernelGGL(hymba_fwd, dim3(grid), dim3(NWAVES * 64), LDS_BYTES, stream, p);
    }
#else
    p.ph_lo = 0; p.ph_hi = N_PHASES;
    void* args[] = {&p};
    hipError_t e = hipLaunchCooperativeKernel((const void*)hymba_fwd, dim3(grid), dim3(NWAVES * 64), args, LDS_BYTES, stream);
    if (e != hipSuccess) fprintf(stderr, "kernel_launch: cooperative launch failed: %s (grid %d)\n", hipGetErrorString(e), grid);
#endif
}
```

Baseline: 8.277 ms.

## Restore explicit layer-1 attention norm, precompute K swizzle offsets, defer softmax row-sum reduction

Layer 1's attention RMSNorm goes back to a separate phase_norm_b16 pass writing A_H. The input GEMM now reads that buffer unscaled, and the per-row rs scaling fused into phase_post, the down-projection epilogue and the weight transpose is removed. The QK^T loop now uses K swizzle offsets precomputed once per attention body instead of recomputing kswz on every call. In the no-max path the permlane32 row-sum reduction is moved from every tile to a single reduction at the end, and the no-max GQA path is forced to pipeline depth 1. The extra norm pass adds memory traffic while the attention changes cut ALU work, and the diff mixes these unrelated edits.

```diff
diff --git a/kernel.hip b/kernel.hip
--- a/kernel.hip
+++ b/kernel.hip
@@ -47,7 +47,7 @@
 
 constexpr int LDS_XB = 131072;
 constexpr int LDS_BYTES = 131072 + 16;
-constexpr size_t WS_BAR = (WS_NEED + 255) / 256 * 256, WS_RS = WS_BAR + 16384, WS_RS2 = WS_RS + (size_t)T * 16 * 4, WS_TOTAL = WS_RS2 + (size_t)T * 16 * 4;
+constexpr size_t WS_BAR = (WS_NEED + 255) / 256 * 256, WS_RS = WS_BAR + 16384, WS_TOTAL = WS_RS + (size_t)T * 16 * 4;
 constexpr size_t WS_SLOTS = WS_BAR + 3456 * 4;
 constexpr int NWAVES = 8;
 
@@ -103,13 +103,13 @@
 };
 struct EpiZ {
     static constexpr bool PERM = true;
-    bf16_t* Z; bf16_t* VB; const float* rs; bool vb_direct;
+    bf16_t* Z; bf16_t* VB; const float* rs;
     __device__ __forceinline__ void operator()(const f32x4 (&acc)[2][2][4][2], const Unit& u, int wr, int wc, int fr, int fq) const {
         const int row0 = u.pm * BM + wr * 64 + fr;
 #pragma unroll
         for (int bj = 0; bj < 2; ++bj) {
             const int g0 = u.pn * BM + bj * HALF + wc * 32;
-            const bool tovb = vb_direct && g0 >= 1472;
+            const bool tovb = g0 >= 1472;
             bf16_t* base = tovb ? VB + (g0 - 1472) + 8 * fq : Z + g0 + 8 * fq; const int ld = tovb ? 256 : INW_PAD;
             if (g0 < INW) {
 #pragma unroll
@@ -326,6 +326,7 @@
 #pragma unroll
     for (int r = 0; r < 16; ++r) p0[r] = __builtin_amdgcn_exp2f(p0[r]);
 }
+template <bool DEFER>
 __device__ __forceinline__ void finishSM(f32x16& p0, f32x16& p1, float alpha, float& l_reg, bf16x8& pa0, bf16x8& pa1, bf16x8& pa2, bf16x8& pa3) {
 #pragma unroll
     for (int r = 0; r < 16; ++r) p1[r] = __builtin_amdgcn_exp2f(p1[r]);
@@ -334,7 +335,7 @@
     for (int r = 0; r < 16; ++r) ps += p0[r];
 #pragma unroll
     for (int r = 0; r < 16; ++r) ps += p1[r];
-    { auto rr = __builtin_amdgcn_permlane32_swap(__float_as_uint(ps), __float_as_uint(ps), false, false);
+    if constexpr (!DEFER) { auto rr = __builtin_amdgcn_permlane32_swap(__float_as_uint(ps), __float_as_uint(ps), false, false);
       ps = __uint_as_float(rr[0]) + __uint_as_float(rr[1]); }
     l_reg = l_reg * alpha + ps;
 #define PK4(P, BASE, OUT) do { u32x4 w = {cvt_pk_bf16(P[BASE + 0], P[BASE + 1]), cvt_pk_bf16(P[BASE + 2], P[BASE + 3]), cvt_pk_bf16(P[BASE + 4], P[BASE + 5]), cvt_pk_bf16(P[BASE + 6], P[BASE + 7])}; \
@@ -342,28 +343,24 @@
     PK4(p0, 0, pa0); PK4(p0, 8, pa1); PK4(p1, 0, pa2); PK4(p1, 8, pa3);
 #undef PK4
 }
+template <int DQK> struct KB { static constexpr int NB = DQK == 192 ? 4 : 8; int b[NB]; };
 template <int DQK, bool ZINIT, bool QREG = false>
-__device__ __forceinline__ void qkt(f32x16& p0, f32x16& p1, const char* Ks, const bf16x8* qr, const char* qrl, int r32, int hi, float negm) {
+__device__ __forceinline__ void qkt(f32x16& p0, f32x16& p1, const char* Ks, const bf16x8* qr, const char* qrl, const KB<DQK>& kb, float negm) {
     if constexpr (!ZINIT) {
 #pragma unroll
         for (int r = 0; r < 16; ++r) { p0[r] = negm; p1[r] = negm; } }
-#pragma unroll
-    for (int d0 = 0; d0 < 8; ++d0) { const int cb = (d0 * 16 + hi * 8) * 2;
-        bf16x8 b0 = *reinterpret_cast<const bf16x8*>(Ks + kswz<DQK>(r32, cb));
-        bf16x8 b1 = *reinterpret_cast<const bf16x8*>(Ks + kswz<DQK>(32 + r32, cb));
-        if (ZINIT && d0 == 0) { p0 = __builtin_amdgcn_mfma_f32_32x32x16_bf16(b0, qr[d0], f32x16{}, 0, 0, 0);
-                                p1 = __builtin_amdgcn_mfma_f32_32x32x16_bf16(b1, qr[d0], f32x16{}, 0, 0, 0); }
-        else { p0 = __builtin_amdgcn_mfma_f32_32x32x16_bf16(b0, qr[d0], p0, 0, 0, 0);
-               p1 = __builtin_amdgcn_mfma_f32_32x32x16_bf16(b1, qr[d0], p1, 0, 0, 0); }
-    }
-    if constexpr (DQK == 192) {
-#pragma unroll
-        for (int d0 = 8; d0 < 12; ++d0) { const int cb = (d0 * 16 + hi * 8) * 2;
-            bf16x8 b0 = *reinterpret_cast<const bf16x8*>(Ks + kswz<DQK>(r32, cb));
-            bf16x8 b1 = *reinterpret_cast<const bf16x8*>(Ks + kswz<DQK>(32 + r32, cb));
-            bf16x8 q; if constexpr (QREG) q = qr[d0]; else q = *reinterpret_cast<const bf16x8*>(qrl + (d0 - 8) * 1024);
-            p0 = __builtin_amdgcn_mfma_f32_32x32x16_bf16(b0, q, p0, 0, 0, 0);
-            p1 = __builtin_amdgcn_mfma_f32_32x32x16_bf16(b1, q, p1, 0, 0, 0); }
+    constexpr int NB = KB<DQK>::NB;
+#pragma unroll
+    for (int d0 = 0; d0 < DQK / 16; ++d0) {
+        const char* a = Ks + kb.b[d0 % NB] + (d0 / NB) * (NB * 32);
+        bf16x8 b0 = *reinterpret_cast<const bf16x8*>(a);
+        bf16x8 b1 = *reinterpret_cast<const bf16x8*>(a + 32 * (DQK * 2));
+        bf16x8 q;
+        if (d0 < 8 || QREG) q = qr[d0]; else q = *reinterpret_cast<const bf16x8*>(qrl + (d0 - 8) * 1024);
+        if (ZINIT && d0 == 0) { p0 = __builtin_amdgcn_mfma_f32_32x32x16_bf16(b0, q, f32x16{}, 0, 0, 0);
+                                p1 = __builtin_amdgcn_mfma_f32_32x32x16_bf16(b1, q, f32x16{}, 0, 0, 0); }
+        else { p0 = __builtin_amdgcn_mfma_f32_32x32x16_bf16(b0, q, p0, 0, 0, 0);
+               p1 = __builtin_amdgcn_mfma_f32_32x32x16_bf16(b1, q, p1, 0, 0, 0); }
     }
 }
 __device__ __forceinline__ int v_st(int k, int c) { const int kk = k; return ((kk >> 3) * 4 + (c >> 5)) * 512 + ((kk & 7) * 32 + (c & 31)) * 2; }
@@ -444,6 +441,9 @@
     const int sr = tid >> 4, sc = (tid & 15) * 8, vst0 = v_st(sr, sc), vst1 = v_st(32 + sr, sc);
     const int rr_ = tid >> 3, rc_ = (tid & 7) * 8;
     const int vb0 = (int)(uintptr_t)V_lds + v_rd_base(lane);
+    KB<DQK> kb;
+#pragma unroll
+    for (int q = 0; q < KB<DQK>::NB; ++q) kb.b[q] = kswz<DQK>(r32, (q * 16 + hi * 8) * 2);
     struct { bf16x8 vs0, vs1, ks0, ks1, kr; } sr_[SDEPTH];
 #define SLOAD(i, k0) do { sr_[i].vs0 = *(const GAS bf16x8*)(&Vh[(long)((k0) + sr) * LDV + sc]); sr_[i].vs1 = *(const GAS bf16x8*)(&Vh[(long)((k0) + 32 + sr) * LDV + sc]); \
     sr_[i].ks0 = *(const GAS bf16x8*)(&Kh[(long)((k0) + sr) * LDK + sc]); sr_[i].ks1 = *(const GAS bf16x8*)(&Kh[(long)((k0) + 32 + sr) * LDK + sc]); \
@@ -460,29 +460,30 @@
     f32x16 pA0, pA1, pB0, pB1; float alA, alB; bf16x8 pa0, pa1, pa2, pa3; const int NT = seq / KVBLK;
     constexpr int SE = 0, SO = SDEPTH - 1;
     SLOAD(SE, 0); asm volatile("s_waitcnt vmcnt(0)" ::: "memory"); SWRITE(0, SE); __syncthreads();
-    qkt<DQK, NOMAX, QREG>(pA0, pA1, K_lds, qr, qrl, r32, hi, 0.f); partialSM<NOMAX ? 2 : 1>(pA0, pA1, m_reg, alA);
+    qkt<DQK, NOMAX, QREG>(pA0, pA1, K_lds, qr, qrl, kb, 0.f); partialSM<NOMAX ? 2 : 1>(pA0, pA1, m_reg, alA);
     SLOAD(SO, KVBLK); if constexpr (SDEPTH == 2) { if (2 < NT) SLOAD(SE, 2 * KVBLK); }
     SWAIT(); SWRITE(1, SO); __syncthreads();
     for (int j = 1; j + 1 < NT; j += 2) {
-        SBAR(); qkt<DQK, NOMAX, QREG>(pB0, pB1, K_lds + SHM_K, qr, qrl, r32, hi, -m_reg);
-        finishSM(pA0, pA1, alA, l_reg, pa0, pa1, pa2, pa3); SBAR();
+        SBAR(); qkt<DQK, NOMAX, QREG>(pB0, pB1, K_lds + SHM_K, qr, qrl, kb, -m_reg);
+        finishSM<NOMAX>(pA0, pA1, alA, l_reg, pa0, pa1, pa2, pa3); SBAR();
         SLOAD(SO, (j + SDEPTH) * KVBLK); SBAR();
         pv_d0(o, vb0, pa0, pa1, pa2, pa3); partialSM<NOMAX ? 2 : 0>(pB0, pB1, m_reg, alB);
         __syncthreads(); SWAIT(); SWRITE(0, SE);
         RESC(alB); __syncthreads();
-        SBAR(); qkt<DQK, NOMAX, QREG>(pA0, pA1, K_lds, qr, qrl, r32, hi, -m_reg);
-        finishSM(pB0, pB1, alB, l_reg, pa0, pa1, pa2, pa3); SBAR();
+        SBAR(); qkt<DQK, NOMAX, QREG>(pA0, pA1, K_lds, qr, qrl, kb, -m_reg);
+        finishSM<NOMAX>(pB0, pB1, alB, l_reg, pa0, pa1, pa2, pa3); SBAR();
         if (SDEPTH == 1 || j + 3 < NT) SLOAD(SE, (j + 1 + SDEPTH) * KVBLK); SBAR();
         pv_d0(o, vb0 + (int)SHM_V, pa0, pa1, pa2, pa3); partialSM<NOMAX ? 2 : 0>(pA0, pA1, m_reg, alA);
         __syncthreads(); SWAIT(); SWRITE(1, SO);
         RESC(alA); __syncthreads();
     }
-    SBAR(); qkt<DQK, NOMAX, QREG>(pB0, pB1, K_lds + SHM_K, qr, qrl, r32, hi, -m_reg);
-    finishSM(pA0, pA1, alA, l_reg, pa0, pa1, pa2, pa3); SBAR();
+    SBAR(); qkt<DQK, NOMAX, QREG>(pB0, pB1, K_lds + SHM_K, qr, qrl, kb, -m_reg);
+    finishSM<NOMAX>(pA0, pA1, alA, l_reg, pa0, pa1, pa2, pa3); SBAR();
     pv_d0(o, vb0, pa0, pa1, pa2, pa3); partialSM<NOMAX ? 2 : 0>(pB0, pB1, m_reg, alB);
     __syncthreads(); RESC(alB);
-    finishSM(pB0, pB1, alB, l_reg, pa0, pa1, pa2, pa3); SBAR();
+    finishSM<NOMAX>(pB0, pB1, alB, l_reg, pa0, pa1, pa2, pa3); SBAR();
     pv_d0(o, vb0 + (int)SHM_V, pa0, pa1, pa2, pa3);
+    if constexpr (NOMAX) { auto rr = __builtin_amdgcn_permlane32_swap(__float_as_uint(l_reg), __float_as_uint(l_reg), false, false); l_reg = __uint_as_float(rr[0]) + __uint_as_float(rr[1]); }
     if (hi == 0) li_l[r32] = l_reg; asm volatile("s_waitcnt lgkmcnt(0)" ::: "memory");
     epilogue<LDO>(o, Ob, lds + 2 * SHM_V + 2 * SHM_K);
     asm volatile("s_waitcnt vmcnt(0)" ::: "memory");
@@ -602,7 +603,7 @@
                   I_UP = (DM / 64) * (DFF / 32), I_DN = (DFF / 64) * (DM / 32), NITEMS = I_IN + I_Q + I_KV + I_O + I_UP + I_DN;
     for (int it = gw; it < NITEMS; it += NGW) {
         int r = it;
-        if (r < I_IN) { transpose_item(w_in, DM, INW, (bf16_t*)(ws + W_IN), scr, r, lane, layer == 0 ? nullptr : p.in[2] + layer * DM); continue; } r -= I_IN;
+        if (r < I_IN) { transpose_item(w_in, DM, INW, (bf16_t*)(ws + W_IN), scr, r, lane); continue; } r -= I_IN;
         if (r < I_Q) { transpose_item(w_q, QLORA, QA_W, (bf16_t*)(ws + W_Q), scr, r, lane); continue; } r -= I_Q;
         if (r < I_KV) { transpose_item(w_kv, KVLORA, KVA_W, (bf16_t*)(ws + W_KV), scr, r, lane); continue; } r -= I_KV;
         if (r < I_O) { transpose_item(w_o, DM, DM, (bf16_t*)(ws + W_O), scr, r, lane); continue; } r -= I_O;
@@ -703,10 +704,8 @@
 }
 
 __device__ __forceinline__ float sum8lanes(float v) { const int l = lane_opaque(); v += shx(v, 1, l); v += shx(v, 2, l); v += shx(v, 4, l); return v; }
-__device__ __forceinline__ void head_norm_rope(const bf16_t* za, const float* g, bf16_t* out, int sl, const float (&sr)[8], const float (&cr)[8], const float (&sc)[8], const float (&cc)[8], float rs) {
+__device__ __forceinline__ void head_norm_rope(const bf16_t* za, const float* g, bf16_t* out, int sl, const float (&sr)[8], const float (&cr)[8], const float (&sc)[8], const float (&cc)[8]) {
     float a[8], b[8], ga[8], gb[8]; ld8f(za, a); ld8f(za + 64, b);
-#pragma unroll
-    for (int e = 0; e < 8; ++e) { a[e] *= rs; b[e] *= rs; }
     *(f32x4*)&ga[0] = *(const f32x4*)(g + 8 * sl); *(f32x4*)&ga[4] = *(const f32x4*)(g + 8 * sl + 4);
     *(f32x4*)&gb[0] = *(const f32x4*)(g + 64 + 8 * sl); *(f32x4*)&gb[4] = *(const f32x4*)(g + 64 + 8 * sl + 4);
     float ss = 0.f;
@@ -738,13 +737,11 @@
         const int tok = grp * 8 + tw;
         const bf16_t* z = Z + (size_t)tok * INW_PAD + 8 * sl;
         const int s = seq_pos(tok); const float prow = (float)(s >> 6), pcol = (float)(s & 63);
-        float rs = 1.f;
-        if (layer > 0) { const float* sp = (const float*)(ws + WS_RS2) + (size_t)tok * 16 + 2 * sl; rs = 1.f / sqrtf(sum8lanes(sp[0] + sp[1]) * (1.f / DM) + EPS); }
         { float v[6][8]; float ss = 0.f;
 #pragma unroll
           for (int c = 0; c < 6; ++c) { ld8f(z + 64 * c, v[c]);
 #pragma unroll
-              for (int e = 0; e < 8; ++e) { v[c][e] *= rs; ss += v[c][e] * v[c][e]; } }
+              for (int e = 0; e < 8; ++e) ss += v[c][e] * v[c][e]; }
           const float rstd = 1.f / sqrtf(sum8lanes(ss) * (1.f / QLORA) + EPS);
 #pragma unroll
           for (int c = 0; c < 6; ++c) { float g[8]; *(f32x4*)&g[0] = *(const f32x4*)(gq + 64 * c + 8 * sl); *(f32x4*)&g[4] = *(const f32x4*)(gq + 64 * c + 8 * sl + 4);
@@ -755,17 +752,14 @@
 #pragma unroll
           for (int c = 0; c < 4; ++c) { ld8f(z + 64 * (6 + c), v[c]);
 #pragma unroll
-              for (int e = 0; e < 8; ++e) { v[c][e] *= rs; ss += v[c][e] * v[c][e]; } }
+              for (int e = 0; e < 8; ++e) ss += v[c][e] * v[c][e]; }
           const float rstd = 1.f / sqrtf(sum8lanes(ss) * (1.f / KVLORA) + EPS);
 #pragma unroll
           for (int c = 0; c < 4; ++c) { float g[8]; *(f32x4*)&g[0] = *(const f32x4*)(gkv + 64 * c + 8 * sl); *(f32x4*)&g[4] = *(const f32x4*)(gkv + 64 * c + 8 * sl + 4);
 #pragma unroll
               for (int e = 0; e < 8; ++e) v[c][e] *= rstd * g[e];
               st8f(CKVN + (size_t)tok * KVLORA + 64 * c + 8 * sl, v[c]); } }
-        { float x[8]; ld8f(z + 640, x);
-#pragma unroll
-          for (int e = 0; e < 8; ++e) x[e] *= rs;
-          const float pos = sl < 4 ? prow : pcol; const bool second = (sl & 2) != 0; const int lnk = lane_opaque();
+        { float x[8]; ld8f(z + 640, x); const float pos = sl < 4 ? prow : pcol; const bool second = (sl & 2) != 0; const int lnk = lane_opaque();
 #pragma unroll
           for (int e = 0; e < 8; ++e) { float sn, cs; sincos_hw(pos * f32_[e], sn, cs); const float y = shx(x[e], 2, lnk);
               x[e] = second ? (x[e] * cs + y * sn) : (x[e] * cs - y * sn); }
@@ -778,15 +772,9 @@
 #pragma unroll
           for (int e = 0; e < 8; ++e) { sincos_hw(prow * f64[e], sr[e], cr[e]); sincos_hw(pcol * f64[e], sc[e], cc[e]); }
 #pragma unroll
-          for (int h = 0; h < 4; ++h) head_norm_rope(z + 704 + 128 * h, gbq, QB + (size_t)tok * 512 + 128 * h + 8 * sl, sl, sr, cr, sc, cc, rs);
-#pragma unroll
-          for (int h = 0; h < 2; ++h) head_norm_rope(z + 1216 + 128 * h, gbk, KB + (size_t)tok * 256 + 128 * h + 8 * sl, sl, sr, cr, sc, cc, rs); }
-        if (layer > 0) {
-#pragma unroll
-            for (int c = 0; c < 4; ++c) { float x[8]; ld8f(z + 1472 + 64 * c, x);
-#pragma unroll
-                for (int e = 0; e < 8; ++e) x[e] *= rs;
-                st8f(VB + (size_t)tok * 256 + 64 * c + 8 * sl, x); } }
+          for (int h = 0; h < 4; ++h) head_norm_rope(z + 704 + 128 * h, gbq, QB + (size_t)tok * 512 + 128 * h + 8 * sl, sl, sr, cr, sc, cc);
+#pragma unroll
+          for (int h = 0; h < 2; ++h) head_norm_rope(z + 1216 + 128 * h, gbk, KB + (size_t)tok * 256 + 128 * h + 8 * sl, sl, sr, cr, sc, cc); }
     }
     { const int ln = lane_opaque(); krmax = fmaxf(krmax, shx(krmax, 8, ln)); krmax = fmaxf(krmax, shx(krmax, 16, ln)); krmax = fmaxf(krmax, shx(krmax, 32, ln)); }
     if (lane == 0) atomicMax((unsigned*)(ws + WS_SLOTS) + 64 * layer + 40, __float_as_uint(krmax));
@@ -837,7 +825,7 @@
                                                                     O + i0 * DM + h * 128, seq, qb * 256, lds); }
 #endif
 #ifndef NO_GQA
-            if (!mla) { if (gqa_nomax) att::attn_body<128, 512, 256, 256, DM, ATT_SD_GQA, true>(QB + i0 * 512 + h * 128, KB + tok0 * 256 + (h >> 1) * 128, nullptr, VB + tok0 * 256 + (h >> 1) * 128,
+            if (!mla) { if (gqa_nomax) att::attn_body<128, 512, 256, 256, DM, 1, true>(QB + i0 * 512 + h * 128, KB + tok0 * 256 + (h >> 1) * 128, nullptr, VB + tok0 * 256 + (h >> 1) * 128,
                                                                 O + i0 * DM + 512 + h * 128, seq, qb * 256, lds);
                         else att::attn_body<128, 512, 256, 256, DM, ATT_SD_GQA, false>(QB + i0 * 512 + h * 128, KB + tok0 * 256 + (h >> 1) * 128, nullptr, VB + tok0 * 256 + (h >> 1) * 128,
                                                                 O + i0 * DM + 512 + h * 128, seq, qb * 256, lds); }
@@ -888,14 +876,15 @@
             phase_weights(p, layer, lds, gw, NGW, wave, lane);
 #endif
             if (layer == 0) phase_norm(x_prompt, x_sample, p.in[2] + layer * DM, (bf16_t*)(ws + A_H), gw, NGW, lane);
+            else phase_norm_b16((const bf16_t*)X, p.in[2] + layer * DM, (bf16_t*)(ws + A_H), gw, NGW, lane);
             __syncthreads();
             }
             SEAM(pb + 0);
         }
         if (IN(pb + 1)) {
             WSP();
-            pg8::Gemm g{layer == 0 ? (const bf16_t*)(ws + A_H) : (const bf16_t*)X, (const bf16_t*)(ws + W_IN), T, INW_PAD, DM}; pg8::StaticOrder S; S.init(T, INW_PAD, G, bid);
-            pg8::EpiZ E{(bf16_t*)(ws + A_Z), (bf16_t*)(ws + A_VB), nullptr, layer == 0};
+            pg8::Gemm g{(const bf16_t*)(ws + A_H), (const bf16_t*)(ws + W_IN), T, INW_PAD, DM}; pg8::StaticOrder S; S.init(T, INW_PAD, G, bid);
+            pg8::EpiZ E{(bf16_t*)(ws + A_Z), (bf16_t*)(ws + A_VB), nullptr};
 #ifndef NO_GEMM
             pg8::gemm_phase(lds, g, S, E);
 #endif
@@ -947,7 +936,7 @@
         if (IN(pb + 8)) {
             WSP();
             pg8::Gemm g{(const bf16_t*)(ws + A_U), (const bf16_t*)(ws + W_DN), T, DM, DFF}; pg8::StaticOrder S; S.init(T, DM, G, bid);
-            pg8::EpiResB16<false> E{layer == DEPTH - 1 ? (bf16_t*)(ws + A_H2) : (bf16_t*)X, X, nullptr, 0, DM, (const float*)(ws + WS_RS), layer == DEPTH - 1 ? nullptr : (float*)(ws + WS_RS2)};
+            pg8::EpiResB16<false> E{layer == DEPTH - 1 ? (bf16_t*)(ws + A_H2) : (bf16_t*)X, X, nullptr, 0, DM, (const float*)(ws + WS_RS), nullptr};
 #ifndef NO_GEMM
             pg8::gemm_phase(lds, g, S, E);
 #endif
```

Result: no change. 8.188 ms (-1.1%).
